# Kernel tuning notes

Measured on AMD Instinct MI355X. Metric: run time of the kernel, lower is better.

Reference implementation:

```python
"""Two-layer conditioned hybrid decoder trunk (causal).

Layer 0 (even): adaLN-modulated pre-RMSNorm -> one combined input projection whose
columns are split between an RG-LRU recurrent group (Griffin) and a stick-breaking
attention group -> concatenation of both group outputs -> one output projection ->
gated residual; then adaLN-modulated conv-gated MLP.
Layer 1 (odd): adaLN-modulated pre-RMSNorm -> sliding-window (128) grouped-query
attention with learned per-head sinks and QK-norm -> gated residual; then the
conv-gated MLP.

Inputs:  x (BATCH, SEQ, D_MODEL) float32, c (BATCH, D_MODEL) float32, parameters.
Output:  (BATCH, SEQ, D_MODEL).
"""
import jax, jax.numpy as jnp
from jax import lax
import numpy as np

D_MODEL = 1024
BATCH = 16
SEQ = 2048
DEPTH = 2

HEAD_DIM = 64
EPS = 1e-6
LRU_WIDTH = D_MODEL // 2
LRU_BLOCKS = 8
LRU_BLOCK = LRU_WIDTH // LRU_BLOCKS
LRU_CONV = 4
LRU_C = 8.0
SB_HEADS = 8
SB_WIDTH = SB_HEADS * HEAD_DIM
Q_BLOCK = 128
N_EVEN_SPLITS = 5
SWA_HEADS = D_MODEL // HEAD_DIM
SWA_KV_HEADS = 4
SWA_GROUP = SWA_HEADS // SWA_KV_HEADS
WINDOW = 128
D_FF = 2816
FFN_CONV = 3
N_EVEN = (DEPTH + 1) // 2
N_ODD = DEPTH // 2


def rms_norm(x, g):
    xf = x.astype(jnp.float32)
    y = xf * lax.rsqrt(jnp.mean(xf * xf, axis=-1, keepdims=True) + EPS)
    return (y * g.astype(jnp.float32)).astype(x.dtype)


def causal_dwconv(x, w, b):
    k_width, ch = w.shape
    y = lax.conv_general_dilated(
        x, w[:, None, :].astype(x.dtype), window_strides=(1,),
        padding=[(k_width - 1, 0)], dimension_numbers=("NWC", "WIO", "NWC"),
        feature_group_count=ch)
    return y + b.astype(x.dtype)


def adaln_params(c, w, b):
    m = jax.nn.silu(c) @ w + b
    return [t[:, None, :] for t in jnp.split(m, 6, axis=-1)]


def rg_lru(x, wa, ba, wx, bx, lam):
    bsz, seq, width = x.shape
    xb = x.reshape(bsz, seq, LRU_BLOCKS, LRU_BLOCK)
    r = jax.nn.sigmoid((jnp.einsum("bsnk,nkj->bsnj", xb, wa).reshape(bsz, seq, width) + ba).astype(jnp.float32))
    i = jax.nn.sigmoid((jnp.einsum("bsnk,nkj->bsnj", xb, wx).reshape(bsz, seq, width) + bx).astype(jnp.float32))
    log_a = -LRU_C * r * jax.nn.softplus(-lam.astype(jnp.float32))
    a = jnp.exp(log_a)
    u = jnp.sqrt(-jnp.expm1(2.0 * log_a)) * (i * x.astype(jnp.float32))

    def combine(e1, e2):
        a1, b1 = e1
        a2, b2 = e2
        return a1 * a2, a2 * b1 + b2

    _, h = lax.associative_scan(combine, (a, u), axis=1)
    return h.astype(x.dtype)


def stick_breaking(q, k, v):
    bsz, seq, heads, dh = q.shape
    nb = seq // Q_BLOCK
    scale = 1.0 / np.sqrt(dh)
    qb = q.reshape(bsz, nb, Q_BLOCK, heads, dh).transpose(1, 0, 3, 2, 4)
    kh = k.transpose(0, 2, 1, 3)
    vh = v.transpose(0, 2, 1, 3)
    kpos = jnp.arange(seq)

    def block(args):
        qi, blk = args
        z = jnp.einsum("bhqd,bhkd->bhqk", qi, kh).astype(jnp.float32) * scale
        qpos = blk * Q_BLOCK + jnp.arange(Q_BLOCK)
        mask = kpos[None, :] < qpos[:, None]
        sp = jnp.where(mask, jax.nn.softplus(z), 0.0)
        rev = lax.cumsum(sp, axis=3, reverse=True)
        w = jnp.exp(jnp.where(mask, z - rev, -jnp.inf))
        return jnp.einsum("bhqk,bhkd->bhqd", w.astype(v.dtype), vh)

    out = lax.map(block, (qb, jnp.arange(nb)))
    return out.transpose(1, 0, 3, 2, 4).reshape(bsz, seq, heads * dh)


def swa_sinks(q, k, v, sinks):
    bsz, seq, _, dh = q.shape
    nb = seq // WINDOW
    scale = 1.0 / np.sqrt(dh)
    qb = q.reshape(bsz, nb, WINDOW, SWA_KV_HEADS, SWA_GROUP, dh)

    def banded(t):
        tb = t.reshape(bsz, nb, WINDOW, SWA_KV_HEADS, dh)
        prev = jnp.concatenate([jnp.zeros_like(tb[:, :1]), tb[:, :-1]], axis=1)
        return jnp.concatenate([prev, tb], axis=2)

    kk, vv = banded(k), banded(v)
    s = jnp.einsum("bnqkgd,bnjkd->bnkgqj", qb, kk).astype(jnp.float32) * scale
    i = jnp.arange(WINDOW)[:, None]
    j = jnp.arange(2 * WINDOW)[None, :]
    band = (j > i) & (j <= i + WINDOW)
    blk = jnp.arange(nb)[:, None, None]
    mask = band[None] & ((j >= WINDOW)[None] | (blk > 0))
    s = jnp.where(mask[None, :, None, None], s, -jnp.inf)
    sink = sinks.astype(jnp.float32).reshape(SWA_KV_HEADS, SWA_GROUP)[None, None, :, :, None, None]
    m = jnp.maximum(jnp.max(s, axis=-1, keepdims=True), sink)
    p = jnp.exp(s - m)
    p = p / (jnp.sum(p, axis=-1, keepdims=True) + jnp.exp(sink - m))
    out = jnp.einsum("bnkgqj,bnjkd->bnqkgd", p.astype(v.dtype), vv)
    return out.reshape(bsz, seq, SWA_HEADS * dh)


def conv_ffn(h, w_gate, w_up, conv_w, conv_b, w_down):
    a = causal_dwconv(h @ w_gate, conv_w, conv_b)
    return (jax.nn.silu(a) * (h @ w_up)) @ w_down


def setup_inputs(seed: int = 0) -> dict:
    key = jax.random.key(seed)
    ks = iter(jax.random.split(key, 40))

    def nrm(shape, scale):
        return jax.random.normal(next(ks), shape, jnp.float32) * scale

    d = D_MODEL
    u = jax.random.uniform(next(ks), (N_EVEN, LRU_WIDTH), jnp.float32, minval=0.9, maxval=0.999)
    a0 = u ** (1.0 / LRU_C)
    lam = jnp.log(a0) - jnp.log1p(-a0)
    return {
        "x": nrm((BATCH, SEQ, d), 1.0),
        "c": nrm((BATCH, d), 1.0),
        "ada_w": nrm((DEPTH, d, 6 * d), 0.5 * d ** -0.5),
        "ada_b": nrm((DEPTH, 6 * d), 0.02),
        "norm_mix_g": 1.0 + nrm((DEPTH, d), 0.02),
        "norm_ffn_g": 1.0 + nrm((DEPTH, d), 0.02),
        "ev_w_in": nrm((N_EVEN, d, N_EVEN_SPLITS * LRU_WIDTH), d ** -0.5),
        "ev_conv_w": nrm((N_EVEN, LRU_CONV, LRU_WIDTH), LRU_CONV ** -0.5),
        "ev_conv_b": nrm((N_EVEN, LRU_WIDTH), 0.02),
        "ev_wa": nrm((N_EVEN, LRU_BLOCKS, LRU_BLOCK, LRU_BLOCK), LRU_BLOCK ** -0.5),
        "ev_ba": nrm((N_EVEN, LRU_WIDTH), 0.02),
        "ev_wx": nrm((N_EVEN, LRU_BLOCKS, LRU_BLOCK, LRU_BLOCK), LRU_BLOCK ** -0.5),
        "ev_bx": nrm((N_EVEN, LRU_WIDTH), 0.02),
        "ev_lam": lam,
        "ev_qn_g": 1.0 + nrm((N_EVEN, HEAD_DIM), 0.02),
        "ev_kn_g": 1.0 + nrm((N_EVEN, HEAD_DIM), 0.02),
        "ev_w_out": nrm((N_EVEN, LRU_WIDTH + SB_WIDTH, d), (LRU_WIDTH + SB_WIDTH) ** -0.5),
        "od_w_in": nrm((N_ODD, d, (SWA_HEADS + 2 * SWA_KV_HEADS) * HEAD_DIM), d ** -0.5),
        "od_qn_g": 1.0 + nrm((N_ODD, HEAD_DIM), 0.02),
        "od_kn_g": 1.0 + nrm((N_ODD, HEAD_DIM), 0.02),
        "od_sinks": nrm((N_ODD, SWA_HEADS), 1.0),
        "od_w_out": nrm((N_ODD, SWA_HEADS * HEAD_DIM, d), (SWA_HEADS * HEAD_DIM) ** -0.5),
        "ffn_w_gate": nrm((DEPTH, d, D_FF), d ** -0.5),
        "ffn_w_up": nrm((DEPTH, d, D_FF), d ** -0.5),
        "ffn_conv_w": nrm((DEPTH, FFN_CONV, D_FF), FFN_CONV ** -0.5),
        "ffn_conv_b": nrm((DEPTH, D_FF), 0.02),
        "ffn_w_down": nrm((DEPTH, D_FF, d), D_FF ** -0.5),
    }


def reference(x, c, ada_w, ada_b, norm_mix_g, norm_ffn_g,
              ev_w_in, ev_conv_w, ev_conv_b, ev_wa, ev_ba, ev_wx, ev_bx, ev_lam,
              ev_qn_g, ev_kn_g, ev_w_out,
              od_w_in, od_qn_g, od_kn_g, od_sinks, od_w_out,
              ffn_w_gate, ffn_w_up, ffn_conv_w, ffn_conv_b, ffn_w_down):
    bsz, seq, _ = x.shape
    for layer in range(DEPTH):
        sh1, sc1, g1, sh2, sc2, g2 = adaln_params(c, ada_w[layer], ada_b[layer])
        h = rms_norm(x, norm_mix_g[layer]) * (1.0 + sc1) + sh1
        if layer % 2 == 0:
            e = layer // 2
            xr, gr, q, k, v = jnp.split(h @ ev_w_in[e], N_EVEN_SPLITS, axis=-1)
            xr = causal_dwconv(xr, ev_conv_w[e], ev_conv_b[e])
            hr = rg_lru(xr, ev_wa[e], ev_ba[e], ev_wx[e], ev_bx[e], ev_lam[e])
            ya = hr * jax.nn.gelu(gr)
            q = rms_norm(q.reshape(bsz, seq, SB_HEADS, HEAD_DIM), ev_qn_g[e])
            k = rms_norm(k.reshape(bsz, seq, SB_HEADS, HEAD_DIM), ev_kn_g[e])
            v = v.reshape(bsz, seq, SB_HEADS, HEAD_DIM)
            yb = stick_breaking(q, k, v)
            mix = jnp.concatenate([ya, yb], axis=-1) @ ev_w_out[e]
        else:
            o = layer // 2
            p = h @ od_w_in[o]
            q_w = SWA_HEADS * HEAD_DIM
            kv_w = SWA_KV_HEADS * HEAD_DIM
            q = rms_norm(p[..., :q_w].reshape(bsz, seq, SWA_HEADS, HEAD_DIM), od_qn_g[o])
            k = rms_norm(p[..., q_w:q_w + kv_w].reshape(bsz, seq, SWA_KV_HEADS, HEAD_DIM), od_kn_g[o])
            v = p[..., q_w + kv_w:].reshape(bsz, seq, SWA_KV_HEADS, HEAD_DIM)
            mix = swa_sinks(q, k, v, od_sinks[o]) @ od_w_out[o]
        x = x + g1 * mix
        h = rms_norm(x, norm_ffn_g[layer]) * (1.0 + sc2) + sh2
        x = x + g2 * conv_ffn(h, ffn_w_gate[layer], ffn_w_up[layer], ffn_conv_w[layer],
                              ffn_conv_b[layer], ffn_w_down[layer])
    return x
```

## Files before the change

### kernel.hip

```cpp
#include <hip/hip_runtime.h>
#include <hip/hip_cooperative_groups.h>
#include <cstdio>
#include <cstdint>
namespace cg = cooperative_groups;

#define LAS __attribute__((address_space(3)))
typedef unsigned short bf16_t;
typedef short bf16x8 __attribute__((ext_vector_type(8)));
typedef short s16x4 __attribute__((ext_vector_type(4)));
typedef float f32x4 __attribute__((ext_vector_type(4)));
typedef float f32x2 __attribute__((ext_vector_type(2)));
typedef float f32x16 __attribute__((ext_vector_type(16)));
typedef unsigned u32x4 __attribute__((ext_vector_type(4)));
typedef unsigned u32x2 __attribute__((ext_vector_type(2)));
typedef __bf16 bf2_t __attribute__((ext_vector_type(2)));

__device__ __forceinline__ unsigned pk2(float lo, float hi) { f32x2 v = {lo, hi}; bf2_t r = __builtin_convertvector(v, bf2_t); return __builtin_bit_cast(unsigned, r); }
__device__ __forceinline__ float bflo(unsigned u) { return __uint_as_float(u << 16); }
__device__ __forceinline__ float bfhi(unsigned u) { return __uint_as_float(u & 0xffff0000u); }
#define LDS_WAIT() asm volatile("s_waitcnt lgkmcnt(0)" ::: "memory")

constexpr int NB = 16, SEQ = 2048, DM = 1024, M = NB * SEQ, FF = 2816;
constexpr float EPS = 1e-6f;
constexpr float LOG2E = 1.4426950408889634f;
constexpr float QSCALE = 0.125f * LOG2E;

constexpr size_t MiB = 1u << 20;
constexpr size_t WS_SSQ1 = 0, WS_SSQ2 = 128 * 1024, WS_SSQ3 = 256 * 1024, WS_ZERO_BYTES = 512 * 1024;
constexpr size_t WS_BAR = 384 * 1024;
constexpr size_t WS_SSQ0 = 512 * 1024;
constexpr size_t WS_MOD = 1 * MiB;
constexpr size_t WS_SHW = 2 * MiB;
constexpr size_t SHW_IN0 = 0, SHW_GU0 = 16 * 2560, SHW_IN1 = SHW_GU0 + 16 * 5632, SHW_GU1 = SHW_IN1 + 16 * 1536;
constexpr size_t WS_HALO = 3 * MiB, WS_FIXP = 15 * MiB, WS_FIXU = 27 * MiB;
constexpr size_t WS_W_IN0 = 40 * MiB, WS_W_OUT0 = 45 * MiB, WS_W_GU0 = 47 * MiB, WS_W_DN0 = 58 * MiB;
constexpr size_t WS_W_IN1 = 64 * MiB, WS_W_OUT1 = 67 * MiB, WS_W_GU1 = 69 * MiB, WS_W_DN1 = 80 * MiB;
constexpr size_t WS_XG = 96 * MiB;
constexpr size_t WS_P = 160 * MiB;
constexpr size_t WS_Y = 320 * MiB;
constexpr size_t WS_ACT = 160 * MiB;
constexpr size_t WS_END = 384 * MiB;

constexpr int LDS_BYTES = 147456;
#ifndef DUP_MASK
#define DUP_MASK 0
#endif

namespace pg8 {
constexpr int BM = 256, BK = 64, HALF = 128, HTB = HALF * BK * 2, STAGE_BYTES = 8 * HTB, NXCD = 8, WGM = 8;
__host__ __device__ __forceinline__ int lds_byte(int r, int c) { const int st = (r >> 4) * 2 + (c >> 5), rr = r & 15, cc = c & 31, ob = rr * 64 + cc * 2; return st * 1024 + (ob ^ (((ob >> 9) & 1) << 5)); }
__host__ __device__ __forceinline__ void stage_rc(int b, int& R, int& C) { const int st = b / 1024, sb = b % 1024, swz = sb ^ (((sb >> 9) & 1) << 5); R = (st >> 1) * 16 + swz / 64; C = (st & 1) * 32 + (swz % 64) / 2; }
struct Unit { int pm, pn; };
struct Gemm { const bf16_t* A; const bf16_t* Bt; int M, N, K; };
struct StaticOrder {
    int nM, nN, nwg, G, c;
    __host__ __device__ void init(int M_, int N_, int G_, int c_) { nM = M_ / BM; nN = N_ / BM; nwg = nM * nN; G = G_; c = c_; }
    __host__ __device__ bool next(int i, Unit& u) const {
        const long L = (long)i * G + c; if (L >= nwg) return false;
        int wgid = (int)L; { const int q = nwg / NXCD, r = nwg % NXCD, xcd = wgid % NXCD, off = wgid / NXCD; wgid = (xcd < r ? xcd * (q + 1) : r * (q + 1) + (xcd - r) * q) + off; }
        const int nig = WGM * nN, gid = wgid / nig, fm = gid * WGM, gsz = (nM - fm) < WGM ? (nM - fm) : WGM;
        u.pm = fm + ((wgid % nig) % gsz); u.pn = (wgid % nig) / gsz; return true;
    }
};

template <class Epi, bool ALIGN_EPI = true, bool SP2 = true>
__device__ __forceinline__ void gemm_phase(LAS unsigned char* lds, const Gemm g, const StaticOrder& S, const Epi& E, const int tid) {
    const int wid = __builtin_amdgcn_readfirstlane(tid >> 6), lane = tid & 63, wr = wid >> 2, wc = wid & 3, fr = lane & 15, fq = lane >> 4;
    const int K = g.K, nt = K / BK;
    unsigned voffA[2];
#pragma unroll
    for (int i = 0; i < 2; ++i) { int R, C; stage_rc(tid * 16 + i * 8192, R, C); voffA[i] = (unsigned)(R * K + C) * 2u; }
    const size_t kstep = (size_t)(BK * 2);
    const size_t hstep = (size_t)HALF * K * 2;
    const size_t tstep = 2 * hstep;
    const unsigned ldsw = (unsigned)wid * 1024u;
    const int aoff = lds_byte(wr * 64 + fr, fq * 8), boff = lds_byte(wc * 32 + fr, fq * 8);
#define PG8_SA(b, h) (((b) * 2 + (h)) * HTB)
#define PG8_SB(b, h) ((4 + (b) * 2 + (h)) * HTB)
#define PG8_STAGE(bufoff, gbase, voff) do { _Pragma("unroll") for (int _i = 0; _i < 2; ++_i) \
        __builtin_amdgcn_global_load_lds((const unsigned*)((const char*)(gbase) + (voff)[_i]), (LAS unsigned*)(lds + (bufoff) + ldsw + _i * 8192), 16, 0, 0); } while (0)
#define PG8_LDA(dst, b, h) do { _Pragma("unroll") for (int m = 0; m < 4; ++m) _Pragma("unroll") for (int k = 0; k < 2; ++k) dst[m][k] = *(const LAS bf16x8*)(lds + PG8_SA(b, h) + aoff + m * 2048 + k * 1024); } while (0)
#define PG8_LDB(dst, b, h) do { _Pragma("unroll") for (int n = 0; n < 2; ++n) _Pragma("unroll") for (int k = 0; k < 2; ++k) dst[n][k] = *(const LAS bf16x8*)(lds + PG8_SB(b, h) + boff + n * 2048 + k * 1024); } while (0)
#define PG8_MMA(ai, bj, At, Bt) do { __builtin_amdgcn_s_setprio(1); _Pragma("unroll") for (int m = 0; m < 4; ++m) _Pragma("unroll") for (int n = 0; n < 2; ++n) _Pragma("unroll") for (int k = 0; k < 2; ++k) \
        acc[ai][bj][m][n] = __builtin_amdgcn_mfma_f32_16x16x32_bf16(Bt[n][k], At[m][k], acc[ai][bj][m][n], 0, 0, 0); __builtin_amdgcn_s_setprio(0); } while (0)
#define PG8_WAIT_V(n) asm volatile("s_waitcnt vmcnt(" #n ")" ::: "memory")
#define PG8_WAIT_L(n) asm volatile("s_waitcnt lgkmcnt(" #n ")" ::: "memory")
#define PG8_BAR __builtin_amdgcn_s_barrier()
#define PG8_SCHED __builtin_amdgcn_sched_barrier(0)
    Unit cur, nxt; int ui = 0;
    if (!S.next(0, cur)) return;
    f32x4 acc[2][2][4][2];
#pragma unroll
    for (int a = 0; a < 2; ++a)
#pragma unroll
        for (int b = 0; b < 2; ++b)
#pragma unroll
            for (int m = 0; m < 4; ++m)
#pragma unroll
                for (int n = 0; n < 2; ++n) acc[a][b][m][n] = (f32x4){0.f, 0.f, 0.f, 0.f};
    bf16x8 At[4][2], B0[2][2], B1[2][2];
    const char* cA = (const char*)g.A + (size_t)cur.pm * tstep; const char* cB = (const char*)g.Bt + (size_t)cur.pn * tstep;
    {
        PG8_STAGE(PG8_SB(0, 0), cB, voffA); PG8_STAGE(PG8_SB(0, 1), cB + hstep, voffA); PG8_STAGE(PG8_SA(0, 0), cA, voffA); PG8_STAGE(PG8_SA(0, 1), cA + hstep, voffA);
        if (wr == 1) PG8_BAR;
        PG8_WAIT_V(2); PG8_BAR;
        PG8_STAGE(PG8_SB(1, 0), cB + kstep, voffA); PG8_STAGE(PG8_SA(1, 0), cA + kstep, voffA); PG8_STAGE(PG8_SB(1, 1), cB + hstep + kstep, voffA);
        PG8_WAIT_V(6); PG8_BAR;
    }
    for (;;) {
        const bool has_next = S.next(ui + 1, nxt);
        const char* nA = has_next ? (const char*)g.A + (size_t)nxt.pm * tstep : cA; const char* nB = has_next ? (const char*)g.Bt + (size_t)nxt.pn * tstep : cB;
        for (int t = 0; t < nt; t += 2) {
            const bool last = (t == nt - 2);
            const char* a1 = cA + (size_t)(t + 1) * kstep;
            const char* a2 = last ? nA : cA + (size_t)(t + 2) * kstep; const char* b2 = last ? nB : cB + (size_t)(t + 2) * kstep;
            const char* a3 = a2 + kstep; const char* b3 = b2 + kstep;
            PG8_LDB(B0, 0, 0); PG8_LDB(B1, 0, 1); PG8_SCHED; PG8_LDA(At, 0, 0); PG8_STAGE(PG8_SA(1, 1), a1 + hstep, voffA);
            PG8_WAIT_V(8); PG8_WAIT_L(0); PG8_BAR; PG8_MMA(0, 0, At, B0); PG8_MMA(0, 1, At, B1); PG8_BAR; PG8_SCHED;
            PG8_LDA(At, 0, 1); PG8_STAGE(PG8_SB(0, 0), b2, voffA); PG8_STAGE(PG8_SB(0, 1), b2 + hstep, voffA); PG8_STAGE(PG8_SA(0, 0), a2, voffA);
            PG8_WAIT_V(8); PG8_WAIT_L(0); PG8_BAR; PG8_MMA(1, 0, At, B0); PG8_MMA(1, 1, At, B1); PG8_BAR; PG8_SCHED;
            PG8_LDB(B0, 1, 0); PG8_LDB(B1, 1, 1); PG8_SCHED; PG8_LDA(At, 1, 0); PG8_STAGE(PG8_SA(0, 1), a2 + hstep, voffA);
            PG8_WAIT_V(8); PG8_WAIT_L(0); PG8_BAR; PG8_MMA(0, 0, At, B0); PG8_MMA(0, 1, At, B1); PG8_BAR; PG8_SCHED;
            PG8_LDA(At, 1, 1); PG8_STAGE(PG8_SB(1, 0), b3, voffA); PG8_STAGE(PG8_SB(1, 1), b3 + hstep, voffA); PG8_STAGE(PG8_SA(1, 0), a3, voffA);
            PG8_WAIT_V(8); PG8_WAIT_L(0); PG8_BAR; PG8_MMA(1, 0, At, B0); PG8_MMA(1, 1, At, B1); PG8_BAR; PG8_SCHED;
        }
        if constexpr (ALIGN_EPI) { if (wr == 0) PG8_BAR; }
        E(acc, cur, wr, wc, fr, fq);
        if (!has_next) break;
#pragma unroll
        for (int a = 0; a < 2; ++a)
#pragma unroll
            for (int b = 0; b < 2; ++b)
#pragma unroll
                for (int m = 0; m < 4; ++m)
#pragma unroll
                    for (int n = 0; n < 2; ++n) acc[a][b][m][n] = (f32x4){0.f, 0.f, 0.f, 0.f};
        cur = nxt; cA = nA; cB = nB; ++ui;
        if constexpr (ALIGN_EPI) { if (wr == 1) PG8_BAR; }
    }
    PG8_WAIT_V(0);
    if constexpr (!ALIGN_EPI) { if (wr == 0) PG8_BAR; }
    PG8_BAR;
#undef PG8_SA
#undef PG8_SB
#undef PG8_STAGE
#undef PG8_LDA
#undef PG8_LDB
#undef PG8_MMA
#undef PG8_WAIT_V
#undef PG8_WAIT_L
#undef PG8_BAR
#undef PG8_SCHED
}
}
using pg8::Unit;


template <int LAYER> struct EpiIn {
    const float* ssq; const float* shw; int N; bf16_t* P; const float* gq; const float* gk;
    __device__ __forceinline__ void operator()(const f32x4 (&acc)[2][2][4][2], const Unit& u, int wr, int wc, int fr, int fq) const {
        const int b = u.pm >> 3;
        bf16_t* base; int ld, col0, mode;
        if (LAYER == 0) { const int region = u.pn >> 1; base = P + (size_t)region * M * 512; ld = 512; col0 = (u.pn & 1) * 256; mode = region == 2 ? 1 : (region == 3 ? 2 : 0); }
        else {
            if (u.pn < 4) { base = P; ld = 1024; col0 = u.pn * 256; mode = 1; }
            else if (u.pn == 4) { base = P + (size_t)M * 1024; ld = 256; col0 = 0; mode = 2; }
            else { base = P + (size_t)M * 1024 + (size_t)M * 256; ld = 256; col0 = 0; mode = 0; }
        }
        const float* bias = shw + (size_t)b * N + u.pn * 256 + wc * 32 + 4 * fq;
        f32x4 bv[2][2];
#pragma unroll
        for (int bj = 0; bj < 2; ++bj)
#pragma unroll
            for (int n = 0; n < 2; ++n) bv[bj][n] = *(const f32x4*)(bias + bj * 128 + n * 16);
        if (mode == 0) {
#pragma unroll
            for (int ai = 0; ai < 2; ++ai)
#pragma unroll
                for (int m = 0; m < 4; ++m) {
                    const int row = u.pm * 256 + ai * 128 + wr * 64 + m * 16 + fr;
                    const float rs = rsqrtf(ssq[row] * (1.0f / 1024.0f) + EPS);
                    bf16_t* rp = base + (size_t)row * ld + col0 + wc * 32 + 4 * fq;
#pragma unroll
                    for (int bj = 0; bj < 2; ++bj)
#pragma unroll
                        for (int n = 0; n < 2; ++n) { const f32x4 v = acc[ai][bj][m][n] * rs + bv[bj][n]; u32x2 w; w.x = pk2(v[0], v[1]); w.y = pk2(v[2], v[3]); *(u32x2*)(rp + bj * 128 + n * 16) = w; }
                }
        } else {
            const float* gn = (mode == 1) ? gq : gk; const float sc = (mode == 1) ? QSCALE : 1.0f;
            f32x4 gv[2][2];
#pragma unroll
            for (int bj = 0; bj < 2; ++bj)
#pragma unroll
                for (int n = 0; n < 2; ++n) gv[bj][n] = *(const f32x4*)(gn + 32 * bj + 16 * n + 4 * fq) * sc;
#pragma unroll
            for (int ai = 0; ai < 2; ++ai)
#pragma unroll
                for (int m = 0; m < 4; ++m) {
                    const int row = u.pm * 256 + ai * 128 + wr * 64 + m * 16 + fr;
                    const float rs = rsqrtf(ssq[row] * (1.0f / 1024.0f) + EPS);
                    f32x4 v[2][2]; float ss = 0.f;
#pragma unroll
                    for (int bj = 0; bj < 2; ++bj)
#pragma unroll
                        for (int n = 0; n < 2; ++n) { v[bj][n] = acc[ai][bj][m][n] * rs + bv[bj][n]; const f32x4 q = v[bj][n] * v[bj][n]; ss += (q[0] + q[1]) + (q[2] + q[3]); }
                    ss += __shfl_xor(ss, 16); ss += __shfl_xor(ss, 32);
                    const float hr = rsqrtf(ss * (1.0f / 64.0f) + EPS);
                    bf16_t* rp = base + (size_t)row * ld + col0 + 64 * wc + 4 * fq;
#pragma unroll
                    for (int bj = 0; bj < 2; ++bj)
#pragma unroll
                        for (int n = 0; n < 2; ++n) { const f32x4 o = v[bj][n] * hr * gv[bj][n]; u32x2 w; w.x = pk2(o[0], o[1]); w.y = pk2(o[2], o[3]); *(u32x2*)(rp + 32 * bj + 16 * n) = w; }
                }
        }
    }
};

template <bool LAST> struct EpiRes {
    const float* xin; float* xout; const float* gate; const float* ng; const float* nsc; bf16_t* xg; float* ssq;
    __device__ __forceinline__ void operator()(const f32x4 (&acc)[2][2][4][2], const Unit& u, int wr, int wc, int fr, int fq) const {
        const int b = u.pm >> 3;
        const int col = u.pn * 256 + wc * 32 + 4 * fq;
        f32x4 gt[2][2], gm[2][2];
#pragma unroll
        for (int bj = 0; bj < 2; ++bj)
#pragma unroll
            for (int n = 0; n < 2; ++n) {
                gt[bj][n] = *(const f32x4*)(gate + (size_t)b * 6144 + col + bj * 128 + n * 16);
                if (!LAST) gm[bj][n] = *(const f32x4*)(ng + col + bj * 128 + n * 16) * (*(const f32x4*)(nsc + (size_t)b * 6144 + col + bj * 128 + n * 16) + 1.0f);
            }
#pragma unroll
        for (int ai = 0; ai < 2; ++ai)
#pragma unroll
            for (int m = 0; m < 4; ++m) {
                const int row = u.pm * 256 + ai * 128 + wr * 64 + m * 16 + fr;
                const size_t off = (size_t)row * 1024 + col;
                float s = 0.f;
#pragma unroll
                for (int bj = 0; bj < 2; ++bj)
#pragma unroll
                    for (int n = 0; n < 2; ++n) {
                        const f32x4 xi = *(const f32x4*)(xin + off + bj * 128 + n * 16);
                        const f32x4 v = xi + gt[bj][n] * acc[ai][bj][m][n];
                        *(f32x4*)(xout + off + bj * 128 + n * 16) = v;
                        if (!LAST) {
                            const f32x4 q = v * v; s += (q[0] + q[1]) + (q[2] + q[3]);
                            const f32x4 o = v * gm[bj][n]; u32x2 w; w.x = pk2(o[0], o[1]); w.y = pk2(o[2], o[3]); *(u32x2*)(xg + off + bj * 128 + n * 16) = w;
                        }
                    }
                if (!LAST) { s += __shfl_xor(s, 16); s += __shfl_xor(s, 32); if (fq == 0) unsafeAtomicAdd(ssq + row, s); }
            }
    }
};

__device__ __forceinline__ f32x4 silu4(f32x4 a) {
    f32x4 r;
#pragma unroll
    for (int e = 0; e < 4; ++e) r[e] = a[e] * __builtin_amdgcn_rcpf(1.0f + __builtin_amdgcn_exp2f(-a[e] * LOG2E));
    return r;
}
template <int N_> __device__ __forceinline__ f32x4 ror4(f32x4 v) {
    f32x4 r;
#pragma unroll
    for (int e = 0; e < 4; ++e) r[e] = __int_as_float(__builtin_amdgcn_update_dpp(0, __float_as_int(v[e]), 0x120 + N_, 0xf, 0xf, false));
    return r;
}
struct EpiGU {
    const float* ssq; const float* shw; const float* cw; const float* cbias; bf16_t* act; float* halo; float* fixp; float* fixu;
    __device__ __forceinline__ void operator()(const f32x4 (&acc)[2][2][4][2], const Unit& u, int wr, int wc, int fr, int fq) const {
        const int b = u.pm >> 3;
        const int fcol = u.pn * 128 + wc * 32 + 4 * fq;
        const float* bias = shw + (size_t)b * 5632 + u.pn * 256 + wc * 32 + 4 * fq;
#pragma unroll
        for (int n = 0; n < 2; ++n) {
            const f32x4 bg = *(const f32x4*)(bias + n * 16), bu = *(const f32x4*)(bias + 128 + n * 16);
            const f32x4 w0 = *(const f32x4*)(cw + fcol + n * 16), w1 = *(const f32x4*)(cw + FF + fcol + n * 16), w2 = *(const f32x4*)(cw + 2 * FF + fcol + n * 16);
            const f32x4 cb = *(const f32x4*)(cbias + fcol + n * 16);
#pragma unroll
            for (int ai = 0; ai < 2; ++ai) {
                const int gs = u.pm * 4 + ai * 2 + wr;
                f32x4 p1 = (f32x4){0.f, 0.f, 0.f, 0.f}, p2 = p1;
#pragma unroll
                for (int m = 0; m < 4; ++m) {
                    const int row = gs * 64 + m * 16 + fr;
                    const float rs = rsqrtf(ssq[row] * (1.0f / 1024.0f) + EPS);
                    const f32x4 g = acc[ai][0][m][n] * rs + bg;
                    const f32x4 up = acc[ai][1][m][n] * rs + bu;
                    const f32x4 c1 = ror4<1>(g), c2 = ror4<2>(g);
                    const f32x4 g1 = fr >= 1 ? c1 : p1;
                    const f32x4 g2 = fr >= 2 ? c2 : p2;
                    if (m == 0 && fr < 2) {
                        f32x4 pp = w2 * g + cb; if (fr == 1) pp = pp + w1 * g1;
                        const size_t fo = ((size_t)gs * 2 + fr) * FF + fcol + n * 16;
                        *(f32x4*)(fixp + fo) = pp; *(f32x4*)(fixu + fo) = up;
                    } else {
                        const f32x4 a = w2 * g + w1 * g1 + w0 * g2 + cb;
                        const f32x4 o = silu4(a) * up;
                        u32x2 w; w.x = pk2(o[0], o[1]); w.y = pk2(o[2], o[3]);
                        *(u32x2*)(act + (size_t)row * FF + fcol + n * 16) = w;
                    }
                    if (m == 3 && fr >= 14) *(f32x4*)(halo + ((size_t)gs * 2 + (fr - 14)) * FF + fcol + n * 16) = g;
                    p1 = c1; p2 = c2;
                }
            }
        }
    }
};

#define MFMA32(a, b, c) __builtin_amdgcn_mfma_f32_32x32x16_bf16((a), (b), (c), 0, 0, 0)
__device__ __forceinline__ int crow(int i, int h) { return (i & 3) + 8 * (i >> 2) + 4 * h; }
__device__ __forceinline__ bf16x8 pack8(float a0, float a1, float a2, float a3, float a4, float a5, float a6, float a7) {
    u32x4 p; p.x = pk2(a0, a1); p.y = pk2(a2, a3); p.z = pk2(a4, a5); p.w = pk2(a6, a7); return __builtin_bit_cast(bf16x8, p);
}
__device__ __forceinline__ bf16x8 tr8(const LAS unsigned char* p_lo, int hi_off) {
    const s16x4 lo = __builtin_amdgcn_ds_read_tr16_b64_v4i16((LAS s16x4*)p_lo);
    const s16x4 hi = __builtin_amdgcn_ds_read_tr16_b64_v4i16((LAS s16x4*)(p_lo + hi_off));
    return __builtin_shufflevector(lo, hi, 0, 1, 2, 3, 4, 5, 6, 7);
}

constexpr int KSTR = 144, VSTR = 192, KBUF = 64 * KSTR, VBUF = 64 * VSTR, SB_VOFF = 2 * KBUF, SB_FLAG = SB_VOFF + 2 * VBUF;
__device__ __forceinline__ void sb_unit(LAS unsigned char* lds, const bf16_t* Q, const bf16_t* K, const bf16_t* V, bf16_t* Y, int b, int h, int qb, int tid, int wid, int lane) {
    const int r = lane & 31, hh = lane >> 5;
    const int q0 = qb * 256, qw0 = q0 + 32 * wid, qblk = qw0 >> 5;
    const size_t rowbase = (size_t)b * SEQ;
    bf16x8 qf[4];
    { const bf16_t* qp = Q + (rowbase + qw0 + r) * 512 + h * 64 + 8 * hh;
#pragma unroll
      for (int s = 0; s < 4; ++s) qf[s] = *(const bf16x8*)(qp + 16 * s); }
    f32x16 O0, O1;
#pragma unroll
    for (int i = 0; i < 16; ++i) { O0[i] = 0.f; O1[i] = 0.f; }
    float carry = 0.f;
    const int nkt = 4 * qb + 4;
    const int srow = tid >> 3, spc = tid & 7;
    const bf16_t* kg = K + (rowbase + srow) * 512 + h * 64 + spc * 8;
    const bf16_t* vg = V + (rowbase + srow) * 512 + h * 64 + spc * 8;
    LAS unsigned* flags = (LAS unsigned*)(lds + SB_FLAG);
    __syncthreads();
    u32x4 kreg = *(const u32x4*)(kg + (size_t)(nkt - 1) * 64 * 512), vreg = *(const u32x4*)(vg + (size_t)(nkt - 1) * 64 * 512);
    *(LAS u32x4*)(lds + srow * KSTR + spc * 16) = kreg; *(LAS u32x4*)(lds + SB_VOFF + srow * VSTR + spc * 16) = vreg;
    __syncthreads();
    int cur = 0;
    const int q4 = (lane & 15) >> 2, p4 = lane & 3, blk = (lane >> 4) & 1;
    const int vlane_off = (4 * hh + q4) * VSTR + 8 * (4 * blk + p4);
    for (int kt = nkt - 1; kt >= 0; --kt) {
        if (kt > 0) { kreg = *(const u32x4*)(kg + (size_t)(kt - 1) * 64 * 512); vreg = *(const u32x4*)(vg + (size_t)(kt - 1) * 64 * 512); }
        const LAS unsigned char* kb_ = lds + cur * KBUF; const LAS unsigned char* vb_ = lds + SB_VOFF + cur * VBUF;
        bool wdone = __all(carry >= 160.0f);
        if (!wdone) {
#pragma unroll
            for (int kb = 1; kb >= 0; --kb) {
                const int kb32 = 2 * kt + kb;
                if (kb32 <= qblk) {
                    const bool diag = (kb32 == qblk);
                    f32x16 z;
#pragma unroll
                    for (int i = 0; i < 16; ++i) z[i] = 0.f;
#pragma unroll
                    for (int s = 0; s < 4; ++s) { const bf16x8 a = *(const LAS bf16x8*)(kb_ + (32 * kb + r) * KSTR + 32 * s + 16 * hh); z = MFMA32(a, qf[s], z); }
                    float sp[16];
#pragma unroll
                    for (int i = 0; i < 16; ++i) {
                        const float e = __builtin_amdgcn_exp2f(z[i]);
                        float v = __builtin_amdgcn_logf(1.0f + e);
                        if (diag && !(crow(i, hh) < r)) v = 0.f;
                        sp[i] = v;
                    }
                    float G[4], Gp[4];
#pragma unroll
                    for (int g = 0; g < 4; ++g) { G[g] = (sp[4 * g] + sp[4 * g + 1]) + (sp[4 * g + 2] + sp[4 * g + 3]); Gp[g] = __shfl_xor(G[g], 32); }
                    float suf = carry; float w[16];
#pragma unroll
                    for (int g = 3; g >= 0; --g) {
                        float run = suf + (hh == 0 ? Gp[g] : 0.f);
#pragma unroll
                        for (int i = 4 * g + 3; i >= 4 * g; --i) {
                            run += sp[i];
                            float wv = __builtin_amdgcn_exp2f(z[i] - run);
                            if (diag && !(crow(i, hh) < r)) wv = 0.f;
                            w[i] = wv;
                        }
                        suf += G[g] + Gp[g];
                    }
                    carry = suf;
#pragma unroll
                    for (int s = 0; s < 2; ++s) {
                        const bf16x8 pf = pack8(w[8 * s], w[8 * s + 1], w[8 * s + 2], w[8 * s + 3], w[8 * s + 4], w[8 * s + 5], w[8 * s + 6], w[8 * s + 7]);
                        const LAS unsigned char* vp = vb_ + (32 * kb + 16 * s) * VSTR + vlane_off;
                        const bf16x8 a0 = tr8(vp, 8 * VSTR), a1 = tr8(vp + 64, 8 * VSTR);
                        O0 = MFMA32(a0, pf, O0); O1 = MFMA32(a1, pf, O1);
                    }
                }
            }
            wdone = __all(carry >= 160.0f);
        }
        if (kt > 0) { *(LAS u32x4*)(lds + (cur ^ 1) * KBUF + srow * KSTR + spc * 16) = kreg; *(LAS u32x4*)(lds + SB_VOFF + (cur ^ 1) * VBUF + srow * VSTR + spc * 16) = vreg; }
        if (lane == 0) flags[(kt & 1) * 8 + wid] = wdone ? 1u : 0u;
        __syncthreads();
        unsigned alld = 1u;
#pragma unroll
        for (int w8 = 0; w8 < 8; ++w8) alld &= flags[(kt & 1) * 8 + w8];
        if (alld) break;
        cur ^= 1;
    }
    bf16_t* yp = Y + (rowbase + qw0 + r) * 1024 + 512 + h * 64 + 4 * hh;
#pragma unroll
    for (int g = 0; g < 4; ++g) {
        u32x2 w0; w0.x = pk2(O0[4 * g], O0[4 * g + 1]); w0.y = pk2(O0[4 * g + 2], O0[4 * g + 3]); *(u32x2*)(yp + 8 * g) = w0;
        u32x2 w1; w1.x = pk2(O1[4 * g], O1[4 * g + 1]); w1.y = pk2(O1[4 * g + 2], O1[4 * g + 3]); *(u32x2*)(yp + 32 + 8 * g) = w1;
    }
}

constexpr int SW_VOFF = 192 * KSTR;
__device__ __forceinline__ void swa_unit(LAS unsigned char* lds, const bf16_t* Q, const bf16_t* K, const bf16_t* V, const float* sinks, bf16_t* Y, int b, int kvh, int qc, int tid, int wid, int lane) {
    const int r = lane & 31, hh = lane >> 5;
    const int head = 4 * kvh + (wid >> 1), qsub = wid & 1;
    const int qw0 = 64 * qc + 32 * qsub;
    const size_t rowbase = (size_t)b * SEQ;
    const int kbase = 64 * qc - 128;
    __syncthreads();
#pragma unroll
    for (int it = 0; it < 3; ++it) {
        const int idx = tid + it * 512, srow = idx >> 3, spc = idx & 7, kpos = kbase + srow;
        u32x4 kv = (u32x4){0u, 0u, 0u, 0u}, vv = (u32x4){0u, 0u, 0u, 0u};
        if (kpos >= 0) { kv = *(const u32x4*)(K + (rowbase + kpos) * 256 + kvh * 64 + spc * 8); vv = *(const u32x4*)(V + (rowbase + kpos) * 256 + kvh * 64 + spc * 8); }
        *(LAS u32x4*)(lds + srow * KSTR + spc * 16) = kv; *(LAS u32x4*)(lds + SW_VOFF + srow * VSTR + spc * 16) = vv;
    }
    bf16x8 qf[4];
    { const bf16_t* qp = Q + (rowbase + qw0 + r) * 1024 + head * 64 + 8 * hh;
#pragma unroll
      for (int s = 0; s < 4; ++s) qf[s] = *(const bf16x8*)(qp + 16 * s); }
    __syncthreads();
    f32x16 O0, O1;
#pragma unroll
    for (int i = 0; i < 16; ++i) { O0[i] = 0.f; O1[i] = 0.f; }
    float mrun = sinks[head] * LOG2E, lsum = (hh == 0) ? 1.0f : 0.0f;
    const int q4 = (lane & 15) >> 2, p4 = lane & 3, blk = (lane >> 4) & 1;
    const int vlane_off = (4 * hh + q4) * VSTR + 8 * (4 * blk + p4);
#pragma unroll
    for (int j = 0; j < 5; ++j) {
        const int rb = qsub + j;
        const int key0 = kbase + 32 * rb;
        if (key0 >= 0) {
            f32x16 z;
#pragma unroll
            for (int i = 0; i < 16; ++i) z[i] = 0.f;
#pragma unroll
            for (int s = 0; s < 4; ++s) { const bf16x8 a = *(const LAS bf16x8*)(lds + (32 * rb + r) * KSTR + 32 * s + 16 * hh); z = MFMA32(a, qf[s], z); }
            float bm = -3.0e38f;
#pragma unroll
            for (int i = 0; i < 16; ++i) {
                bool valid = true;
                if (j == 0) valid = (crow(i, hh) > r);
                if (j == 4) valid = (crow(i, hh) <= r);
                if (!valid) z[i] = -3.0e38f;
                bm = fmaxf(bm, z[i]);
            }
            bm = fmaxf(bm, __shfl_xor(bm, 32));
            const float mnew = fmaxf(mrun, bm);
            const float alpha = __builtin_amdgcn_exp2f(mrun - mnew);
            mrun = mnew;
            float w[16]; float ps = 0.f;
#pragma unroll
            for (int i = 0; i < 16; ++i) { w[i] = __builtin_amdgcn_exp2f(z[i] - mnew); ps += w[i]; }
            lsum = lsum * alpha + ps;
#pragma unroll
            for (int i = 0; i < 16; ++i) { O0[i] *= alpha; O1[i] *= alpha; }
#pragma unroll
            for (int s = 0; s < 2; ++s) {
                const bf16x8 pf = pack8(w[8 * s], w[8 * s + 1], w[8 * s + 2], w[8 * s + 3], w[8 * s + 4], w[8 * s + 5], w[8 * s + 6], w[8 * s + 7]);
                const LAS unsigned char* vp = lds + SW_VOFF + (32 * rb + 16 * s) * VSTR + vlane_off;
                const bf16x8 a0 = tr8(vp, 8 * VSTR), a1 = tr8(vp + 64, 8 * VSTR);
                O0 = MFMA32(a0, pf, O0); O1 = MFMA32(a1, pf, O1);
            }
        }
    }
    lsum += __shfl_xor(lsum, 32);
    const float inv = 1.0f / lsum;
    bf16_t* yp = Y + (rowbase + qw0 + r) * 1024 + head * 64 + 4 * hh;
#pragma unroll
    for (int g = 0; g < 4; ++g) {
        u32x2 w0; w0.x = pk2(O0[4 * g] * inv, O0[4 * g + 1] * inv); w0.y = pk2(O0[4 * g + 2] * inv, O0[4 * g + 3] * inv); *(u32x2*)(yp + 8 * g) = w0;
        u32x2 w1; w1.x = pk2(O1[4 * g] * inv, O1[4 * g + 1] * inv); w1.y = pk2(O1[4 * g + 2] * inv, O1[4 * g + 3] * inv); *(u32x2*)(yp + 32 + 8 * g) = w1;
    }
}

constexpr int XCS = 68;
struct LruArgs { const bf16_t* XR; const bf16_t* GR; bf16_t* Y; const float* convw; const float* convb; const float* wa; const float* ba; const float* wx; const float* bx; const float* lam; };
__device__ __forceinline__ void lru_item(LAS unsigned char* lds, const LruArgs& A, int item, int tid, int wid, int lane) {
    const int b = item >> 4, n = (item >> 1) & 7, half = item & 1;
    const int r = lane & 31, hh = lane >> 5;
    const int co = lane & 7, tsub = lane >> 3;
    const size_t rowbase = (size_t)b * SEQ;
    LAS float* xcw = (LAS float*)(lds + wid * (32 * XCS * 4));
    LAS float* exch = (LAS float*)(lds + 8 * (32 * XCS * 4));
    float cw[4][8], cbv[8];
#pragma unroll
    for (int k = 0; k < 4; ++k)
#pragma unroll
        for (int j = 0; j < 8; ++j) cw[k][j] = A.convw[k * 512 + 64 * n + 8 * co + j];
#pragma unroll
    for (int j = 0; j < 8; ++j) cbv[j] = A.convb[64 * n + 8 * co + j];
    bf16x8 waf[4], wxf[4];
#pragma unroll
    for (int s = 0; s < 4; ++s) {
        float ta[8], tx[8];
#pragma unroll
        for (int j = 0; j < 8; ++j) { const int idx = (n * 64 + 16 * s + 8 * hh + j) * 64 + 32 * half + r; ta[j] = A.wa[idx]; tx[j] = A.wx[idx]; }
        waf[s] = pack8(ta[0], ta[1], ta[2], ta[3], ta[4], ta[5], ta[6], ta[7]);
        wxf[s] = pack8(tx[0], tx[1], tx[2], tx[3], tx[4], tx[5], tx[6], tx[7]);
    }
    const int c = 64 * n + 32 * half + r;
    const float ba_c = A.ba[c], bx_c = A.bx[c];
    const float lam_c = A.lam[c];
    const float spl2 = 8.0f * (fmaxf(-lam_c, 0.f) + log1pf(expf(-fabsf(lam_c)))) * LOG2E;
    __syncthreads();
    float hin = 0.f;
    for (int pass = 0; pass < 2; ++pass) {
        float hstate = hin, Aw = 1.0f;
        for (int blk = 0; blk < 8; ++blk) {
            const int tb = 256 * wid + 32 * blk;
#pragma unroll
            for (int p = 0; p < 4; ++p) {
                const int tl = 8 * p + tsub, t = tb + tl;
                float av[8];
#pragma unroll
                for (int j = 0; j < 8; ++j) av[j] = cbv[j];
#pragma unroll
                for (int k = 0; k < 4; ++k) {
                    const int tt = t - 3 + k;
                    if (tt >= 0) {
                        const u32x4 raw = *(const u32x4*)(A.XR + (rowbase + tt) * 512 + 64 * n + 8 * co);
                        av[0] += cw[k][0] * bflo(raw.x); av[1] += cw[k][1] * bfhi(raw.x); av[2] += cw[k][2] * bflo(raw.y); av[3] += cw[k][3] * bfhi(raw.y);
                        av[4] += cw[k][4] * bflo(raw.z); av[5] += cw[k][5] * bfhi(raw.z); av[6] += cw[k][6] * bflo(raw.w); av[7] += cw[k][7] * bfhi(raw.w);
                    }
                }
                *(LAS f32x4*)(xcw + tl * XCS + 8 * co) = (f32x4){av[0], av[1], av[2], av[3]};
                *(LAS f32x4*)(xcw + tl * XCS + 8 * co + 4) = (f32x4){av[4], av[5], av[6], av[7]};
            }
            LDS_WAIT();
            f32x16 R, I;
#pragma unroll
            for (int i = 0; i < 16; ++i) { R[i] = 0.f; I[i] = 0.f; }
#pragma unroll
            for (int s = 0; s < 4; ++s) {
                const f32x4 a0 = *(const LAS f32x4*)(xcw + r * XCS + 16 * s + 8 * hh), a1 = *(const LAS f32x4*)(xcw + r * XCS + 16 * s + 8 * hh + 4);
                const bf16x8 af = pack8(a0[0], a0[1], a0[2], a0[3], a1[0], a1[1], a1[2], a1[3]);
                R = MFMA32(af, waf[s], R); I = MFMA32(af, wxf[s], I);
            }
            float av_[16], uv_[16];
#pragma unroll
            for (int i = 0; i < 16; ++i) {
                const float xcf = xcw[crow(i, hh) * XCS + 32 * half + r];
                const float rr = __builtin_amdgcn_rcpf(1.0f + __builtin_amdgcn_exp2f(-(R[i] + ba_c) * LOG2E));
                const float ii = __builtin_amdgcn_rcpf(1.0f + __builtin_amdgcn_exp2f(-(I[i] + bx_c) * LOG2E));
                const float la2 = -rr * spl2;
                const float a = __builtin_amdgcn_exp2f(la2);
                const float y = la2 * (2.0f / LOG2E);
                const float om = (y > -0.25f) ? -y * (1.0f + y * (0.5f + y * ((1.0f / 6.0f) + y * ((1.0f / 24.0f) + y * (1.0f / 120.0f))))) : 1.0f - a * a;
                av_[i] = a; uv_[i] = sqrtf(om) * ii * xcf;
            }
            asm volatile("" ::: "memory");
            float Ag[4], Bg[4], pA[4], pB[4];
#pragma unroll
            for (int g = 0; g < 4; ++g) {
                Ag[g] = (av_[4 * g] * av_[4 * g + 1]) * (av_[4 * g + 2] * av_[4 * g + 3]);
                Bg[g] = ((uv_[4 * g] * av_[4 * g + 1] + uv_[4 * g + 1]) * av_[4 * g + 2] + uv_[4 * g + 2]) * av_[4 * g + 3] + uv_[4 * g + 3];
                pA[g] = __shfl_xor(Ag[g], 32); pB[g] = __shfl_xor(Bg[g], 32);
            }
            float hcur = hstate, start[4];
#pragma unroll
            for (int g = 0; g < 4; ++g) {
                const float A0 = hh == 0 ? Ag[g] : pA[g], B0 = hh == 0 ? Bg[g] : pB[g];
                const float A1 = hh == 0 ? pA[g] : Ag[g], B1 = hh == 0 ? pB[g] : Bg[g];
                const float s0 = hcur; hcur = A0 * hcur + B0;
                const float s1 = hcur; hcur = A1 * hcur + B1;
                start[g] = hh == 0 ? s0 : s1; Aw *= A0 * A1;
            }
            if (pass == 1) {
#pragma unroll
                for (int g = 0; g < 4; ++g) {
                    float hv = start[g];
#pragma unroll
                    for (int i = 4 * g; i < 4 * g + 4; ++i) {
                        hv = av_[i] * hv + uv_[i];
                        const size_t row = rowbase + tb + crow(i, hh);
                        const float gv = bflo((unsigned)A.GR[row * 512 + c]);
                        const float yy = 0.7978845608028654f * (gv + 0.044715f * gv * gv * gv);
                        const float ge = gv * __builtin_amdgcn_rcpf(1.0f + __builtin_amdgcn_exp2f(-2.0f * LOG2E * yy));
                        A.Y[row * 1024 + c] = (bf16_t)(pk2(hv * ge, 0.f) & 0xffffu);
                    }
                }
            }
            hstate = hcur;
        }
        if (pass == 0) {
            if (hh == 0) { exch[(wid * 32 + r) * 2] = Aw; exch[(wid * 32 + r) * 2 + 1] = hstate; }
            __syncthreads();
            hin = 0.f;
            for (int w8 = 0; w8 < wid; ++w8) hin = exch[(w8 * 32 + r) * 2] * hin + exch[(w8 * 32 + r) * 2 + 1];
        }
    }
}

__device__ __forceinline__ float wave_sum(float v) {
#pragma unroll
    for (int o = 1; o < 64; o <<= 1) v += __shfl_xor(v, o);
    return v;
}
__device__ __forceinline__ int headperm(int n) { return (n & ~255) | (((n >> 5) & 1) << 7) | (((n >> 6) & 3) << 5) | (n & 31); }
__device__ __forceinline__ void transpose_item(const float* W, int N, bf16_t* WT, int K, int dst_row0, int k0, int n0, LAS float* scr, int lane) {
    float tv[32];
#pragma unroll
    for (int i = 0; i < 32; ++i) { const int kk = 2 * i + (lane >> 5); tv[i] = W[(size_t)(k0 + kk) * N + n0 + (lane & 31)]; }
#pragma unroll
    for (int i = 0; i < 32; ++i) { const int kk = 2 * i + (lane >> 5); scr[kk * 33 + (lane & 31)] = tv[i]; }
    LDS_WAIT();
    const int c8 = lane & 7;
#pragma unroll
    for (int j = 0; j < 4; ++j) { const int n = (lane >> 3) + 8 * j; const LAS float* s = scr + (8 * c8) * 33 + n;
        u32x4 o; o.x = pk2(s[0 * 33], s[1 * 33]); o.y = pk2(s[2 * 33], s[3 * 33]); o.z = pk2(s[4 * 33], s[5 * 33]); o.w = pk2(s[6 * 33], s[7 * 33]);
        *(u32x4*)(WT + (size_t)(dst_row0 + n) * K + k0 + 8 * c8) = o; }
    LDS_WAIT();
}


#define XB_TMO      128
#define XB_XCNT(j)  (256  + 64 * (j))
#define XB_XSUB(j)  (1280 + 64 * (j))
#define XB_XGEN(j)  (2304 + 64 * (j))
#define XB_TOP      3328
#define XB_TOPGEN   3392
#define XCD_BAR_WORDS 3456
#define XB_SPIN_CAP (1u << 20)
__device__ __forceinline__ unsigned xb_ld(unsigned* p)              { return __hip_atomic_load(p, __ATOMIC_RELAXED, __HIP_MEMORY_SCOPE_AGENT); }
__device__ __forceinline__ unsigned xb_add(unsigned* p, unsigned v) { return __hip_atomic_fetch_add(p, v, __ATOMIC_RELAXED, __HIP_MEMORY_SCOPE_AGENT); }
__device__ __forceinline__ unsigned xb_xcc_id() { return (unsigned)__builtin_amdgcn_s_getreg((3 << 11) | 20) & 0xFu; }
#define XB_SPIN(cond, bar) do { unsigned _sp = 0; while (cond) { __builtin_amdgcn_s_sleep(1); \
    if ((++_sp & 255u) == 0u) { if (xb_ld(&(bar)[XB_TMO])) break; if (_sp > XB_SPIN_CAP) { atomicAdd(&(bar)[XB_TMO], 1u); break; } } } } while (0)
struct XcdBarrier { unsigned* bar; unsigned x; volatile LAS unsigned* st; };
__device__ __forceinline__ void xcd_barrier_complete(unsigned* bar, unsigned x, unsigned& nloc, unsigned& nx) {
    const unsigned G = gridDim.x * gridDim.y * gridDim.z;
    unsigned sum, cnt, mine, sp = 0u;
    for (;;) {
        sum = 0u; cnt = 0u; mine = 0u;
#pragma unroll
        for (unsigned j = 0; j < 16; ++j) { const unsigned c = xb_ld(&bar[XB_XCNT(j)]); sum += c; cnt += (c > 0u) ? 1u : 0u; mine = (j == x) ? c : mine; }
        if (sum == G) break;
        __builtin_amdgcn_s_sleep(1);
        if ((++sp & 255u) == 0u) { if (xb_ld(&bar[XB_TMO])) break; if (sp > XB_SPIN_CAP) { atomicAdd(&bar[XB_TMO], 1u); break; } }
    }
    nloc = mine > 0u ? mine : 1u; nx = cnt > 0u ? cnt : 1u;
}
__device__ __forceinline__ void xcd_barrier(const XcdBarrier& b, const bool leader) {
    asm volatile("s_waitcnt vmcnt(0)" ::: "memory");
    __syncthreads();
    if (leader) {
        unsigned* bar = b.bar;
        __builtin_amdgcn_s_waitcnt(0);
        unsigned nloc = b.st[0], nx = b.st[1];
        if (nloc == 0u) { xcd_barrier_complete(bar, b.x, nloc, nx); b.st[0] = nloc; b.st[1] = nx; }
        const unsigned old = xb_add(&bar[XB_XSUB(b.x)], 1u);
        const unsigned gen = old / nloc;
        if (old + 1u == (gen + 1u) * nloc) {
            __builtin_amdgcn_fence(__ATOMIC_RELEASE, "agent");
            asm volatile("s_waitcnt vmcnt(0)" ::: "memory");
            const unsigned og = xb_add(&bar[XB_TOP], 1u);
            const unsigned tg = og / nx;
            if (og + 1u == (tg + 1u) * nx) xb_add(&bar[XB_TOPGEN], 1u);
            else XB_SPIN(xb_ld(&bar[XB_TOPGEN]) == tg, bar);
            __builtin_amdgcn_fence(__ATOMIC_ACQUIRE, "agent");
            xb_add(&bar[XB_XGEN(b.x)], 1u);
            asm volatile("s_waitcnt vmcnt(0)" ::: "memory");
        } else {
            XB_SPIN(xb_ld(&bar[XB_XGEN(b.x)]) == gen, bar);
            __builtin_amdgcn_fence(__ATOMIC_ACQUIRE, "agent");
            asm volatile("s_waitcnt vmcnt(0)" ::: "memory");
        }
    }
    __syncthreads();
}

struct Args { const float* in[27]; float* out; unsigned char* ws; };

__global__ void __launch_bounds__(512, 2) fwd_mega(Args args) {
    extern __shared__ __attribute__((aligned(16))) unsigned char lds_raw[];
    LAS unsigned char* lds = (LAS unsigned char*)lds_raw;
    cg::grid_group grid = cg::this_grid();
#define GSYNC_CG() do { grid.sync(); } while (0)
#define GSYNC() do { int l_; asm volatile("v_mbcnt_lo_u32_b32 %0, -1, 0\n\tv_mbcnt_hi_u32_b32 %0, -1, %0" : "=v"(l_)); xcd_barrier(xbar, wid_s == 0 && l_ == 0); } while (0)
    const int G = gridDim.x, bid = blockIdx.x, NGW = G * 8;
    const int wid_s = __builtin_amdgcn_readfirstlane((int)threadIdx.x >> 6);
    XcdBarrier xbar;
    {
        volatile LAS unsigned* st = (volatile LAS unsigned*)(lds + 139264);
        if (threadIdx.x < 4) st[threadIdx.x] = 0u;
        __syncthreads();
        xbar.bar = (unsigned*)(args.ws + WS_BAR); xbar.x = xb_xcc_id(); xbar.st = st;
        if (threadIdx.x == 0) (void)xb_add(&xbar.bar[XB_XCNT(xbar.x)], 1u);
    }
#define PHASE_IDS int lane_; asm volatile("v_mbcnt_lo_u32_b32 %0, -1, 0\n\tv_mbcnt_hi_u32_b32 %0, -1, %0" : "=v"(lane_)); const int lane = lane_ & 63; const int wid = wid_s; const int tid = wid * 64 + lane; const int gw = bid * 8 + wid; (void)gw;
    unsigned char* ws = args.ws;
    const float* x = args.in[0]; const float* cc = args.in[1]; const float* ada_w = args.in[2]; const float* ada_b = args.in[3];
    const float* norm_mix_g = args.in[4]; const float* norm_ffn_g = args.in[5];
    float* MOD = (float*)(ws + WS_MOD); float* SHW = (float*)(ws + WS_SHW);
    float* SSQ0 = (float*)(ws + WS_SSQ0); float* SSQ1 = (float*)(ws + WS_SSQ1); float* SSQ2 = (float*)(ws + WS_SSQ2); float* SSQ3 = (float*)(ws + WS_SSQ3);
    bf16_t* XG = (bf16_t*)(ws + WS_XG); bf16_t* PB = (bf16_t*)(ws + WS_P); bf16_t* YB = (bf16_t*)(ws + WS_Y); bf16_t* ACT = (bf16_t*)(ws + WS_ACT);
    float* HALO = (float*)(ws + WS_HALO); float* FIXP = (float*)(ws + WS_FIXP); float* FIXU = (float*)(ws + WS_FIXU);
    bf16_t* W_IN0 = (bf16_t*)(ws + WS_W_IN0); bf16_t* W_OUT0 = (bf16_t*)(ws + WS_W_OUT0); bf16_t* W_GU0 = (bf16_t*)(ws + WS_W_GU0); bf16_t* W_DN0 = (bf16_t*)(ws + WS_W_DN0);
    bf16_t* W_IN1 = (bf16_t*)(ws + WS_W_IN1); bf16_t* W_OUT1 = (bf16_t*)(ws + WS_W_OUT1); bf16_t* W_GU1 = (bf16_t*)(ws + WS_W_GU1); bf16_t* W_DN1 = (bf16_t*)(ws + WS_W_DN1);

    for (int item = bid; item < 256; item += G) {
        PHASE_IDS
        const int l = item >> 7, chunk = item & 127;
        LAS float* sl = (LAS float*)lds;
        LAS float* part = (LAS float*)(lds + 65536);
        __syncthreads();
        for (int idx = tid; idx < 16384; idx += 512) { const float v = cc[idx]; sl[idx] = v / (1.0f + __expf(-v)); }
        __syncthreads();
        float acc[16];
#pragma unroll
        for (int bb = 0; bb < 16; ++bb) acc[bb] = 0.f;
        const int colc = chunk * 48 + (lane < 48 ? lane : 47);
        const float* Wp = ada_w + (size_t)l * 1024 * 6144 + colc;
        for (int k = 128 * wid; k < 128 * wid + 128; k += 16) {
            float wv[16];
#pragma unroll
            for (int j = 0; j < 16; ++j) wv[j] = Wp[(size_t)(k + j) * 6144];
#pragma unroll
            for (int j4 = 0; j4 < 4; ++j4)
#pragma unroll
                for (int bb = 0; bb < 16; ++bb) { const f32x4 s4 = *(const LAS f32x4*)(sl + bb * 1024 + k + 4 * j4); acc[bb] += (s4[0] * wv[4 * j4] + s4[1] * wv[4 * j4 + 1]) + (s4[2] * wv[4 * j4 + 2] + s4[3] * wv[4 * j4 + 3]); }
        }
#pragma unroll
        for (int bb = 0; bb < 16; ++bb) part[(wid * 16 + bb) * 64 + lane] = acc[bb];
        __syncthreads();
        for (int o = tid; o < 1024; o += 512) {
            const int bb = o >> 6, cl = o & 63;
            if (cl < 48) {
                float sacc = ada_b[l * 6144 + chunk * 48 + cl];
#pragma unroll
                for (int w8 = 0; w8 < 8; ++w8) sacc += part[(w8 * 16 + bb) * 64 + cl];
                MOD[((size_t)l * 16 + bb) * 6144 + chunk * 48 + cl] = sacc;
            }
        }
        __syncthreads();
    }
    {
        PHASE_IDS
        LAS float* scr = (LAS float*)(lds + wid * 16384);
        constexpr int NITEMS = 1280 + 512 + 3 * 1408 + 768 + 512 + 3 * 1408;
        for (int it = gw; it < NITEMS; it += NGW) {
            int rI = it; const float* W; int N, K; bf16_t* WT; int mapk;
            if (rI < 1280) { W = args.in[6]; N = 2560; K = 1024; WT = W_IN0; mapk = 1; }
            else if ((rI -= 1280) < 512) { W = args.in[16]; N = 1024; K = 1024; WT = W_OUT0; mapk = 0; }
            else if ((rI -= 512) < 1408) { W = args.in[22]; N = FF; K = 1024; WT = W_GU0; mapk = 3; }
            else if ((rI -= 1408) < 1408) { W = args.in[23]; N = FF; K = 1024; WT = W_GU0; mapk = 4; }
            else if ((rI -= 1408) < 1408) { W = args.in[26]; N = 1024; K = FF; WT = W_DN0; mapk = 0; }
            else if ((rI -= 1408) < 768) { W = args.in[17]; N = 1536; K = 1024; WT = W_IN1; mapk = 2; }
            else if ((rI -= 768) < 512) { W = args.in[21]; N = 1024; K = 1024; WT = W_OUT1; mapk = 0; }
            else if ((rI -= 512) < 1408) { W = args.in[22] + (size_t)1024 * FF; N = FF; K = 1024; WT = W_GU1; mapk = 3; }
            else if ((rI -= 1408) < 1408) { W = args.in[23] + (size_t)1024 * FF; N = FF; K = 1024; WT = W_GU1; mapk = 4; }
            else { rI -= 1408; W = args.in[26] + (size_t)FF * 1024; N = 1024; K = FF; WT = W_DN1; mapk = 0; }
            const int nblk = N / 32, kb = rI / nblk, nb = rI % nblk, k0 = 64 * kb, n0 = 32 * nb;
            int d0 = n0;
            if (mapk == 1) { const int region = n0 >> 9; if (region == 2 || region == 3) d0 = headperm(n0); }
            else if (mapk == 2) { if (n0 < 1280) d0 = headperm(n0); }
            else if (mapk == 3) d0 = 256 * (n0 >> 7) + (n0 & 127);
            else if (mapk == 4) d0 = 256 * (n0 >> 7) + 128 + (n0 & 127);
            transpose_item(W, N, WT, K, d0, k0, n0, scr, lane);
        }
    }
    GSYNC_CG();

    {
    PHASE_IDS
    for (int m0 = gw; m0 < M; m0 += 2 * NGW) {
        const int m1 = (m0 + NGW < M) ? m0 + NGW : m0;
        f32x4 v[2][4], gm[2][4];
#pragma unroll
        for (int rr = 0; rr < 2; ++rr) {
            const int m = rr ? m1 : m0; const int bb = m >> 11;
            const f32x4* xr = (const f32x4*)(x + (size_t)m * 1024) + lane;
            const f32x4* gp = (const f32x4*)norm_mix_g + lane;
            const f32x4* sp = (const f32x4*)(MOD + (size_t)bb * 6144 + 1024) + lane;
#pragma unroll
            for (int j = 0; j < 4; ++j) { v[rr][j] = xr[64 * j]; gm[rr][j] = gp[64 * j] * (sp[64 * j] + 1.0f); }
        }
#pragma unroll
        for (int rr = 0; rr < 2; ++rr) {
            const int m = rr ? m1 : m0;
            u32x2* op = (u32x2*)(XG + (size_t)m * 1024) + lane;
            float sacc = 0.f;
#pragma unroll
            for (int j = 0; j < 4; ++j) {
                const f32x4 q = v[rr][j] * v[rr][j]; sacc += (q[0] + q[1]) + (q[2] + q[3]);
                const f32x4 o = v[rr][j] * gm[rr][j]; u32x2 w; w.x = pk2(o[0], o[1]); w.y = pk2(o[2], o[3]); op[64 * j] = w;
            }
            sacc = wave_sum(sacc);
            if (lane == 0) SSQ0[m] = sacc;
        }
    }
    for (int gi = 0; gi < 4; ++gi) {
        const bf16_t* Wt; int N; const float* shp; float* outp;
        if (gi == 0) { Wt = W_IN0; N = 2560; shp = MOD; outp = SHW + SHW_IN0; }
        else if (gi == 1) { Wt = W_GU0; N = 5632; shp = MOD + 3 * 1024; outp = SHW + SHW_GU0; }
        else if (gi == 2) { Wt = W_IN1; N = 1536; shp = MOD + (size_t)16 * 6144; outp = SHW + SHW_IN1; }
        else { Wt = W_GU1; N = 5632; shp = MOD + (size_t)16 * 6144 + 3 * 1024; outp = SHW + SHW_GU1; }
        LAS float* shl = (LAS float*)lds;
        __syncthreads();
        for (int idx = tid; idx < 16384; idx += 512) shl[idx] = shp[(size_t)(idx >> 10) * 6144 + (idx & 1023)];
        __syncthreads();
        for (int p = gw; p < N; p += NGW) {
            asm volatile("" ::: "memory");
            const u32x4 r0 = *(const u32x4*)(Wt + (size_t)p * 1024 + 8 * lane), r1 = *(const u32x4*)(Wt + (size_t)p * 1024 + 512 + 8 * lane);
            float wv[16];
            wv[0] = bflo(r0.x); wv[1] = bfhi(r0.x); wv[2] = bflo(r0.y); wv[3] = bfhi(r0.y); wv[4] = bflo(r0.z); wv[5] = bfhi(r0.z); wv[6] = bflo(r0.w); wv[7] = bfhi(r0.w);
            wv[8] = bflo(r1.x); wv[9] = bfhi(r1.x); wv[10] = bflo(r1.y); wv[11] = bfhi(r1.y); wv[12] = bflo(r1.z); wv[13] = bfhi(r1.z); wv[14] = bflo(r1.w); wv[15] = bfhi(r1.w);
            float d[16];
#pragma unroll
            for (int bb = 0; bb < 16; ++bb) {
                const LAS float* sb_ = shl + bb * 1024 + 8 * lane;
                const f32x4 s0 = *(const LAS f32x4*)(sb_), s1 = *(const LAS f32x4*)(sb_ + 4), s2 = *(const LAS f32x4*)(sb_ + 512), s3 = *(const LAS f32x4*)(sb_ + 516);
                d[bb] = (wv[0] * s0[0] + wv[1] * s0[1]) + (wv[2] * s0[2] + wv[3] * s0[3]) + (wv[4] * s1[0] + wv[5] * s1[1]) + (wv[6] * s1[2] + wv[7] * s1[3])
                      + (wv[8] * s2[0] + wv[9] * s2[1]) + (wv[10] * s2[2] + wv[11] * s2[3]) + (wv[12] * s3[0] + wv[13] * s3[1]) + (wv[14] * s3[2] + wv[15] * s3[3]);
            }
            const bool h5 = (lane & 32) != 0, h4 = (lane & 16) != 0, h3 = (lane & 8) != 0, h2 = (lane & 4) != 0;
            float e8[8], e4[4], e2[2];
#pragma unroll
            for (int j = 0; j < 8; ++j) { const float snd = h5 ? d[j] : d[j + 8], kp = h5 ? d[j + 8] : d[j]; e8[j] = kp + __shfl_xor(snd, 32); }
#pragma unroll
            for (int j = 0; j < 4; ++j) { const float snd = h4 ? e8[j] : e8[j + 4], kp = h4 ? e8[j + 4] : e8[j]; e4[j] = kp + __shfl_xor(snd, 16); }
#pragma unroll
            for (int j = 0; j < 2; ++j) { const float snd = h3 ? e4[j] : e4[j + 2], kp = h3 ? e4[j + 2] : e4[j]; e2[j] = kp + __shfl_xor(snd, 8); }
            float tot; { const float snd = h2 ? e2[0] : e2[1], kp = h2 ? e2[1] : e2[0]; tot = kp + __shfl_xor(snd, 4); }
            tot += __shfl_xor(tot, 2); tot += __shfl_xor(tot, 1);
            const int bsel = (h5 ? 8 : 0) + (h4 ? 4 : 0) + (h3 ? 2 : 0) + (h2 ? 1 : 0);
            if ((lane & 3) == 0) outp[(size_t)bsel * N + p] = tot;
        }
    }
    }
    GSYNC();

    pg8::StaticOrder S;
    {
        PHASE_IDS
        pg8::Gemm g{XG, W_IN0, M, 2560, 1024}; S.init(M, 2560, G, bid);
        EpiIn<0> E{SSQ0, SHW + SHW_IN0, 2560, PB, args.in[14], args.in[15]};
        pg8::gemm_phase<EpiIn<0>>(lds, g, S, E, tid);
    }
    GSYNC();

    {
        const bf16_t* XR = PB; const bf16_t* GR = PB + (size_t)M * 512; const bf16_t* Qb = PB + (size_t)2 * M * 512; const bf16_t* Kb = PB + (size_t)3 * M * 512; const bf16_t* Vb = PB + (size_t)4 * M * 512;
        PHASE_IDS
        LruArgs LA{XR, GR, YB, args.in[7], args.in[8], args.in[9], args.in[10], args.in[11], args.in[12], args.in[13]};
        for (int rep = 0; rep < ((DUP_MASK & 1) ? 2 : 1); ++rep) {
        for (int item = bid; item < 256; item += G) lru_item(lds, LA, item, tid, wid, lane);
        for (int u = bid; u < 1024; u += G) {
            const int rr = u >> 8, i = u & 255, hi = i >> 7, bh = i & 127;
            int qb;
            if (rr == 0) qb = hi ? 6 : 7; else if (rr == 1) qb = hi ? 5 : 4; else if (rr == 2) qb = hi ? 2 : 3; else qb = hi ? 1 : 0;
            sb_unit(lds, Qb, Kb, Vb, YB, bh >> 3, bh & 7, qb, tid, wid, lane);
        }
        }
    }
    GSYNC();

    {
        PHASE_IDS
        pg8::Gemm g{YB, W_OUT0, M, 1024, 1024}; S.init(M, 1024, G, bid);
        EpiRes<false> E{x, args.out, MOD + 2 * 1024, norm_ffn_g, MOD + 4 * 1024, XG, SSQ1};
        pg8::gemm_phase<EpiRes<false>>(lds, g, S, E, tid);
    }
    GSYNC();

    for (int layer = 0; layer < 2; ++layer) {
        if (layer == 1) {
            {
                PHASE_IDS
                pg8::Gemm g{XG, W_IN1, M, 1536, 1024}; S.init(M, 1536, G, bid);
                EpiIn<1> E{SSQ2, SHW + SHW_IN1, 1536, PB, args.in[18], args.in[19]};
                pg8::gemm_phase<EpiIn<1>>(lds, g, S, E, tid);
            }
            GSYNC();
            {
                const bf16_t* Qb = PB; const bf16_t* Kb = PB + (size_t)M * 1024; const bf16_t* Vb = Kb + (size_t)M * 256;
                PHASE_IDS
                for (int u = bid; u < 2048; u += G) { const int qc = u & 31, kvh = (u >> 5) & 3, bb = u >> 7; swa_unit(lds, Qb, Kb, Vb, args.in[20], YB, bb, kvh, qc, tid, wid, lane); }
            }
            GSYNC();
            {
                PHASE_IDS
                pg8::Gemm g{YB, W_OUT1, M, 1024, 1024}; S.init(M, 1024, G, bid);
                EpiRes<false> E{args.out, args.out, MOD + (size_t)16 * 6144 + 2 * 1024, norm_ffn_g + 1024, MOD + (size_t)16 * 6144 + 4 * 1024, XG, SSQ3};
                pg8::gemm_phase<EpiRes<false>>(lds, g, S, E, tid);
            }
            GSYNC();
        }
        {
            PHASE_IDS
            pg8::Gemm g{XG, layer ? W_GU1 : W_GU0, M, 5632, 1024}; S.init(M, 5632, G, bid);
            EpiGU E{layer ? SSQ3 : SSQ1, SHW + (layer ? SHW_GU1 : SHW_GU0), args.in[24] + (size_t)layer * 3 * FF, args.in[25] + (size_t)layer * FF, ACT, HALO, FIXP, FIXU};
            for (int rep = 0; rep < ((DUP_MASK & 2) ? 2 : 1); ++rep) pg8::gemm_phase<EpiGU>(lds, g, S, E, tid);
        }
        GSYNC();
        {
            PHASE_IDS
            const float* cw = args.in[24] + (size_t)layer * 3 * FF;
            for (int idx = bid * 512 + tid; idx < 512 * 2 * 704; idx += G * 512) {
                const int c4 = idx % 704, sr = idx / 704, s = sr & 1, gs = sr >> 1;
                const size_t fo = ((size_t)gs * 2 + s) * FF + 4 * c4;
                f32x4 a = *(const f32x4*)(FIXP + fo); const f32x4 up = *(const f32x4*)(FIXU + fo);
                if ((gs & 31) != 0) {
                    const f32x4 h1 = *(const f32x4*)(HALO + ((size_t)(gs - 1) * 2 + 1) * FF + 4 * c4);
                    const f32x4 w0 = *(const f32x4*)(cw + 4 * c4);
                    if (s == 0) { const f32x4 h2 = *(const f32x4*)(HALO + ((size_t)(gs - 1) * 2) * FF + 4 * c4); const f32x4 w1 = *(const f32x4*)(cw + FF + 4 * c4); a = a + w1 * h1 + w0 * h2; }
                    else a = a + w0 * h1;
                }
                const f32x4 o = silu4(a) * up; u32x2 w; w.x = pk2(o[0], o[1]); w.y = pk2(o[2], o[3]);
                *(u32x2*)(ACT + (size_t)(gs * 64 + s) * FF + 4 * c4) = w;
            }
        }
        GSYNC();
        if (layer == 0) {
            PHASE_IDS
            pg8::Gemm g{ACT, W_DN0, M, 1024, FF}; S.init(M, 1024, G, bid);
            EpiRes<false> E{args.out, args.out, MOD + 5 * 1024, norm_mix_g + 1024, MOD + (size_t)16 * 6144 + 1 * 1024, XG, SSQ2};
            pg8::gemm_phase<EpiRes<false>>(lds, g, S, E, tid);
            GSYNC();
        } else {
            PHASE_IDS
            pg8::Gemm g{ACT, W_DN1, M, 1024, FF}; S.init(M, 1024, G, bid);
            EpiRes<true> E{args.out, args.out, MOD + (size_t)16 * 6144 + 5 * 1024, nullptr, nullptr, nullptr, nullptr};
            pg8::gemm_phase<EpiRes<true>>(lds, g, S, E, tid);
        }
    }
}

extern "C" void kernel_launch(void* const* d_in, const int* in_sizes, int n_in, void* d_out, int out_size, void* d_ws, size_t ws_size, hipStream_t stream) {
    static int grid = 0;
    if (grid == 0) {
        if (n_in != 27 || out_size != M * DM || ws_size < WS_END) { fprintf(stderr, "kernel_launch: unexpected shapes (n_in %d out %d ws %zu)\n", n_in, out_size, ws_size); grid = -1; return; }
        int dev = 0, cus = 0, per_cu = 0;
        (void)hipGetDevice(&dev);
        (void)hipDeviceGetAttribute(&cus, hipDeviceAttributeMultiprocessorCount, dev);
        (void)hipFuncSetAttribute((const void*)fwd_mega, hipFuncAttributeMaxDynamicSharedMemorySize, LDS_BYTES);
        (void)hipOccupancyMaxActiveBlocksPerMultiprocessor(&per_cu, (const void*)fwd_mega, 512, LDS_BYTES);
        (void)hipGetLastError();
        grid = cus;
        if (per_cu < 1) fprintf(stderr, "kernel_launch: occupancy query says %d blocks/CU\n", per_cu);
    }
    if (grid < 0) return;
    (void)hipMemsetAsync(d_ws, 0, WS_ZERO_BYTES, stream);
    Args a{};
    for (int i = 0; i < 27; ++i) a.in[i] = (const float*)d_in[i];
    a.out = (float*)d_out; a.ws = (unsigned char*)d_ws;
    void* kargs[] = {&a};
    hipError_t e = hipLaunchCooperativeKernel((const void*)fwd_mega, dim3(grid), dim3(512), kargs, LDS_BYTES, stream);
    if (e != hipSuccess) fprintf(stderr, "cooperative launch failed: %s (grid %d)\n", hipGetErrorString(e), grid);
}
```

Baseline: 2.191 ms.

## Store intermediate residual stream in bf16 and streamline epilogue addressing

The residual stream between layers is now kept in a bf16 scratch buffer (XS) instead of round-tripping fp32 through the output. This halves the residual read/write traffic in the out-projection and down-projection epilogues, at the cost of rounding the residual to bf16 between sublayers. The epilogues also precompute the per-row rsqrt values, use 32-bit byte offsets for addressing, and replace __shfl_xor with explicit ds_bpermute. DUP_MASK-gated duplicate-phase loops for timing experiments are added but stay off by default.

```diff
diff --git a/kernel.hip b/kernel.hip
--- a/kernel.hip
+++ b/kernel.hip
@@ -19,6 +19,7 @@
 __device__ __forceinline__ float bflo(unsigned u) { return __uint_as_float(u << 16); }
 __device__ __forceinline__ float bfhi(unsigned u) { return __uint_as_float(u & 0xffff0000u); }
 #define LDS_WAIT() asm volatile("s_waitcnt lgkmcnt(0)" ::: "memory")
+__device__ __forceinline__ float sx(float v, int mask, int lane) { return __int_as_float(__builtin_amdgcn_ds_bpermute((lane ^ mask) << 2, __float_as_int(v))); }
 
 constexpr int NB = 16, SEQ = 2048, DM = 1024, M = NB * SEQ, FF = 2816;
 constexpr float EPS = 1e-6f;
@@ -39,7 +40,8 @@
 constexpr size_t WS_P = 160 * MiB;
 constexpr size_t WS_Y = 320 * MiB;
 constexpr size_t WS_ACT = 160 * MiB;
-constexpr size_t WS_END = 384 * MiB;
+constexpr size_t WS_XS = 384 * MiB;
+constexpr size_t WS_END = 448 * MiB;
 
 constexpr int LDS_BYTES = 147456;
 #ifndef DUP_MASK
@@ -156,10 +158,16 @@
 using pg8::Unit;
 
 
+#define GLD4(base, boff) (*(const f32x4*)((const char*)(base) + (unsigned)(boff)))
+#define GST4(base, boff, v) (*(f32x4*)((char*)(base) + (unsigned)(boff)) = (v))
+#define GST2(base, boff, v) (*(u32x2*)((char*)(base) + (unsigned)(boff)) = (v))
+#define GLD1(base, boff) (*(const float*)((const char*)(base) + (unsigned)(boff)))
+
 template <int LAYER> struct EpiIn {
     const float* ssq; const float* shw; int N; bf16_t* P; const float* gq; const float* gk;
-    __device__ __forceinline__ void operator()(const f32x4 (&acc)[2][2][4][2], const Unit& u, int wr, int wc, int fr, int fq) const {
-        const int b = u.pm >> 3;
+    __device__ __forceinline__ void operator()(const f32x4 (&acc)[2][2][4][2], const Unit& u, int wr, int wc, int fr_in, int fq_in) const {
+        int fr = fr_in, fq = fq_in; asm volatile("" : "+v"(fr), "+v"(fq));
+        const int b = u.pm >> 3; const int lane_e = fq * 16 + fr;
         bf16_t* base; int ld, col0, mode;
         if (LAYER == 0) { const int region = u.pn >> 1; base = P + (size_t)region * M * 512; ld = 512; col0 = (u.pn & 1) * 256; mode = region == 2 ? 1 : (region == 3 ? 2 : 0); }
         else {
@@ -167,24 +175,36 @@
             else if (u.pn == 4) { base = P + (size_t)M * 1024; ld = 256; col0 = 0; mode = 2; }
             else { base = P + (size_t)M * 1024 + (size_t)M * 256; ld = 256; col0 = 0; mode = 0; }
         }
-        const float* bias = shw + (size_t)b * N + u.pn * 256 + wc * 32 + 4 * fq;
+        const float* bias = shw + (size_t)b * N + u.pn * 256;
+        const unsigned boff = (unsigned)(wc * 32 + 4 * fq) * 4u;
         f32x4 bv[2][2];
 #pragma unroll
         for (int bj = 0; bj < 2; ++bj)
 #pragma unroll
-            for (int n = 0; n < 2; ++n) bv[bj][n] = *(const f32x4*)(bias + bj * 128 + n * 16);
+            for (int n = 0; n < 2; ++n) bv[bj][n] = GLD4(bias, boff + (bj * 128 + n * 16) * 4);
+        const int row0 = u.pm * 256 + wr * 64 + fr;
+        float rsv[2][4];
+#pragma unroll
+        for (int ai = 0; ai < 2; ++ai)
+#pragma unroll
+            for (int m = 0; m < 4; ++m) rsv[ai][m] = GLD1(ssq, (unsigned)row0 * 4u + (ai * 128 + m * 16) * 4);
+#pragma unroll
+        for (int ai = 0; ai < 2; ++ai)
+#pragma unroll
+            for (int m = 0; m < 4; ++m) rsv[ai][m] = rsqrtf(rsv[ai][m] * (1.0f / 1024.0f) + EPS);
+        const unsigned ldb = (unsigned)ld * 2u;
         if (mode == 0) {
+            const unsigned o0 = (unsigned)row0 * ldb + (unsigned)(col0 + wc * 32 + 4 * fq) * 2u;
 #pragma unroll
             for (int ai = 0; ai < 2; ++ai)
 #pragma unroll
                 for (int m = 0; m < 4; ++m) {
-                    const int row = u.pm * 256 + ai * 128 + wr * 64 + m * 16 + fr;
-                    const float rs = rsqrtf(ssq[row] * (1.0f / 1024.0f) + EPS);
-                    bf16_t* rp = base + (size_t)row * ld + col0 + wc * 32 + 4 * fq;
+                    const float rs = rsv[ai][m];
+                    const unsigned ro = o0 + (unsigned)(ai * 128 + m * 16) * ldb;
 #pragma unroll
                     for (int bj = 0; bj < 2; ++bj)
 #pragma unroll
-                        for (int n = 0; n < 2; ++n) { const f32x4 v = acc[ai][bj][m][n] * rs + bv[bj][n]; u32x2 w; w.x = pk2(v[0], v[1]); w.y = pk2(v[2], v[3]); *(u32x2*)(rp + bj * 128 + n * 16) = w; }
+                        for (int n = 0; n < 2; ++n) { const f32x4 v = acc[ai][bj][m][n] * rs + bv[bj][n]; u32x2 w; w.x = pk2(v[0], v[1]); w.y = pk2(v[2], v[3]); GST2(base, ro + (bj * 128 + n * 16) * 2, w); }
                 }
         } else {
             const float* gn = (mode == 1) ? gq : gk; const float sc = (mode == 1) ? QSCALE : 1.0f;
@@ -192,64 +212,84 @@
 #pragma unroll
             for (int bj = 0; bj < 2; ++bj)
 #pragma unroll
-                for (int n = 0; n < 2; ++n) gv[bj][n] = *(const f32x4*)(gn + 32 * bj + 16 * n + 4 * fq) * sc;
+                for (int n = 0; n < 2; ++n) gv[bj][n] = GLD4(gn, (unsigned)(4 * fq) * 4u + (32 * bj + 16 * n) * 4) * sc;
+            const unsigned o0 = (unsigned)row0 * ldb + (unsigned)(col0 + 64 * wc + 4 * fq) * 2u;
 #pragma unroll
             for (int ai = 0; ai < 2; ++ai)
 #pragma unroll
                 for (int m = 0; m < 4; ++m) {
-                    const int row = u.pm * 256 + ai * 128 + wr * 64 + m * 16 + fr;
-                    const float rs = rsqrtf(ssq[row] * (1.0f / 1024.0f) + EPS);
+                    const float rs = rsv[ai][m];
                     f32x4 v[2][2]; float ss = 0.f;
 #pragma unroll
                     for (int bj = 0; bj < 2; ++bj)
 #pragma unroll
                         for (int n = 0; n < 2; ++n) { v[bj][n] = acc[ai][bj][m][n] * rs + bv[bj][n]; const f32x4 q = v[bj][n] * v[bj][n]; ss += (q[0] + q[1]) + (q[2] + q[3]); }
-                    ss += __shfl_xor(ss, 16); ss += __shfl_xor(ss, 32);
+                    ss += sx(ss, 16, lane_e); ss += sx(ss, 32, lane_e);
                     const float hr = rsqrtf(ss * (1.0f / 64.0f) + EPS);
-                    bf16_t* rp = base + (size_t)row * ld + col0 + 64 * wc + 4 * fq;
+                    const unsigned ro = o0 + (unsigned)(ai * 128 + m * 16) * ldb;
 #pragma unroll
                     for (int bj = 0; bj < 2; ++bj)
 #pragma unroll
-                        for (int n = 0; n < 2; ++n) { const f32x4 o = v[bj][n] * hr * gv[bj][n]; u32x2 w; w.x = pk2(o[0], o[1]); w.y = pk2(o[2], o[3]); *(u32x2*)(rp + 32 * bj + 16 * n) = w; }
+                        for (int n = 0; n < 2; ++n) { const f32x4 o = v[bj][n] * hr * gv[bj][n]; u32x2 w; w.x = pk2(o[0], o[1]); w.y = pk2(o[2], o[3]); GST2(base, ro + (32 * bj + 16 * n) * 2, w); }
                 }
         }
     }
 };
 
-template <bool LAST> struct EpiRes {
-    const float* xin; float* xout; const float* gate; const float* ng; const float* nsc; bf16_t* xg; float* ssq;
-    __device__ __forceinline__ void operator()(const f32x4 (&acc)[2][2][4][2], const Unit& u, int wr, int wc, int fr, int fq) const {
-        const int b = u.pm >> 3;
+#define GLD2(base, boff) (*(const u32x2*)((const char*)(base) + (unsigned)(boff)))
+template <bool IN_F32, bool OUT_F32, bool LAST> struct EpiRes {
+    const void* xin; void* xout; const float* gate; const float* ng; const float* nsc; bf16_t* xg; float* ssq;
+    __device__ __forceinline__ void operator()(const f32x4 (&acc)[2][2][4][2], const Unit& u, int wr, int wc, int fr_in, int fq_in) const {
+        int fr = fr_in, fq = fq_in; asm volatile("" : "+v"(fr), "+v"(fq));
+        const int b = u.pm >> 3; const int lane_e = fq * 16 + fr; (void)lane_e;
         const int col = u.pn * 256 + wc * 32 + 4 * fq;
+        const float* gtp = gate + (size_t)b * 6144; const float* nsp = LAST ? gate : nsc + (size_t)b * 6144;
         f32x4 gt[2][2], gm[2][2];
 #pragma unroll
         for (int bj = 0; bj < 2; ++bj)
 #pragma unroll
             for (int n = 0; n < 2; ++n) {
-                gt[bj][n] = *(const f32x4*)(gate + (size_t)b * 6144 + col + bj * 128 + n * 16);
-                if (!LAST) gm[bj][n] = *(const f32x4*)(ng + col + bj * 128 + n * 16) * (*(const f32x4*)(nsc + (size_t)b * 6144 + col + bj * 128 + n * 16) + 1.0f);
-            }
-#pragma unroll
-        for (int ai = 0; ai < 2; ++ai)
-#pragma unroll
-            for (int m = 0; m < 4; ++m) {
-                const int row = u.pm * 256 + ai * 128 + wr * 64 + m * 16 + fr;
-                const size_t off = (size_t)row * 1024 + col;
+                const unsigned co = (unsigned)col * 4u + (bj * 128 + n * 16) * 4;
+                gt[bj][n] = GLD4(gtp, co);
+                if (!LAST) gm[bj][n] = GLD4(ng, co) * (GLD4(nsp, co) + 1.0f);
+            }
+        const int row0 = u.pm * 256 + wr * 64 + fr;
+        const unsigned e0 = (unsigned)row0 * 1024u + (unsigned)col;
+#pragma unroll
+        for (int hb = 0; hb < 4; ++hb) {
+            const int ai = hb >> 1;
+            f32x4 xi[2][2][2];
+#pragma unroll
+            for (int mm = 0; mm < 2; ++mm)
+#pragma unroll
+                for (int bj = 0; bj < 2; ++bj)
+#pragma unroll
+                    for (int n = 0; n < 2; ++n) {
+                        const unsigned eo = e0 + (unsigned)((ai * 128 + ((hb & 1) * 2 + mm) * 16) * 1024 + bj * 128 + n * 16);
+                        if (IN_F32) xi[mm][bj][n] = GLD4(xin, eo * 4u);
+                        else { const u32x2 r2 = GLD2(xin, eo * 2u); xi[mm][bj][n] = (f32x4){bflo(r2.x), bfhi(r2.x), bflo(r2.y), bfhi(r2.y)}; }
+                    }
+#pragma unroll
+            for (int mm = 0; mm < 2; ++mm) {
+                const int m = (hb & 1) * 2 + mm;
+                const unsigned ro = e0 + (unsigned)((ai * 128 + m * 16) * 1024);
                 float s = 0.f;
 #pragma unroll
                 for (int bj = 0; bj < 2; ++bj)
 #pragma unroll
                     for (int n = 0; n < 2; ++n) {
-                        const f32x4 xi = *(const f32x4*)(xin + off + bj * 128 + n * 16);
-                        const f32x4 v = xi + gt[bj][n] * acc[ai][bj][m][n];
-                        *(f32x4*)(xout + off + bj * 128 + n * 16) = v;
+                        const f32x4 v = xi[mm][bj][n] + gt[bj][n] * acc[ai][bj][m][n];
+                        const unsigned eo = ro + (unsigned)(bj * 128 + n * 16);
+                        if (OUT_F32) GST4(xout, eo * 4u, v);
+                        else { u32x2 w; w.x = pk2(v[0], v[1]); w.y = pk2(v[2], v[3]); GST2(xout, eo * 2u, w); }
                         if (!LAST) {
                             const f32x4 q = v * v; s += (q[0] + q[1]) + (q[2] + q[3]);
-                            const f32x4 o = v * gm[bj][n]; u32x2 w; w.x = pk2(o[0], o[1]); w.y = pk2(o[2], o[3]); *(u32x2*)(xg + off + bj * 128 + n * 16) = w;
+                            const f32x4 o = v * gm[bj][n]; u32x2 w; w.x = pk2(o[0], o[1]); w.y = pk2(o[2], o[3]); GST2(xg, eo * 2u, w);
                         }
                     }
-                if (!LAST) { s += __shfl_xor(s, 16); s += __shfl_xor(s, 32); if (fq == 0) unsafeAtomicAdd(ssq + row, s); }
-            }
+                if (!LAST) { s += sx(s, 16, lane_e); s += sx(s, 32, lane_e); if (fq == 0) unsafeAtomicAdd(ssq + (row0 + ai * 128 + m * 16), s); }
+            }
+        }
     }
 };
 
@@ -267,23 +307,36 @@
 }
 struct EpiGU {
     const float* ssq; const float* shw; const float* cw; const float* cbias; bf16_t* act; float* halo; float* fixp; float* fixu;
-    __device__ __forceinline__ void operator()(const f32x4 (&acc)[2][2][4][2], const Unit& u, int wr, int wc, int fr, int fq) const {
+    __device__ __forceinline__ void operator()(const f32x4 (&acc)[2][2][4][2], const Unit& u, int wr, int wc, int fr_in, int fq_in) const {
+        int fr = fr_in, fq = fq_in; asm volatile("" : "+v"(fr), "+v"(fq));
         const int b = u.pm >> 3;
         const int fcol = u.pn * 128 + wc * 32 + 4 * fq;
-        const float* bias = shw + (size_t)b * 5632 + u.pn * 256 + wc * 32 + 4 * fq;
+        const float* bias = shw + (size_t)b * 5632 + u.pn * 256;
+        const unsigned boff = (unsigned)(wc * 32 + 4 * fq) * 4u;
+        const int row0 = u.pm * 256 + wr * 64 + fr;
+        float rsv[2][4];
+#pragma unroll
+        for (int ai = 0; ai < 2; ++ai)
+#pragma unroll
+            for (int m = 0; m < 4; ++m) rsv[ai][m] = GLD1(ssq, (unsigned)row0 * 4u + (ai * 128 + m * 16) * 4);
+#pragma unroll
+        for (int ai = 0; ai < 2; ++ai)
+#pragma unroll
+            for (int m = 0; m < 4; ++m) rsv[ai][m] = rsqrtf(rsv[ai][m] * (1.0f / 1024.0f) + EPS);
+        const unsigned aoff0 = ((unsigned)row0 * (unsigned)FF + (unsigned)fcol) * 2u;
 #pragma unroll
         for (int n = 0; n < 2; ++n) {
-            const f32x4 bg = *(const f32x4*)(bias + n * 16), bu = *(const f32x4*)(bias + 128 + n * 16);
-            const f32x4 w0 = *(const f32x4*)(cw + fcol + n * 16), w1 = *(const f32x4*)(cw + FF + fcol + n * 16), w2 = *(const f32x4*)(cw + 2 * FF + fcol + n * 16);
-            const f32x4 cb = *(const f32x4*)(cbias + fcol + n * 16);
+            const f32x4 bg = GLD4(bias, boff + n * 64), bu = GLD4(bias, boff + 512 + n * 64);
+            const unsigned co = (unsigned)fcol * 4u + n * 64;
+            const f32x4 w0 = GLD4(cw, co), w1 = GLD4(cw, co + FF * 4), w2 = GLD4(cw, co + 2 * FF * 4);
+            const f32x4 cb = GLD4(cbias, co);
 #pragma unroll
             for (int ai = 0; ai < 2; ++ai) {
                 const int gs = u.pm * 4 + ai * 2 + wr;
                 f32x4 p1 = (f32x4){0.f, 0.f, 0.f, 0.f}, p2 = p1;
 #pragma unroll
                 for (int m = 0; m < 4; ++m) {
-                    const int row = gs * 64 + m * 16 + fr;
-                    const float rs = rsqrtf(ssq[row] * (1.0f / 1024.0f) + EPS);
+                    const float rs = rsv[ai][m];
                     const f32x4 g = acc[ai][0][m][n] * rs + bg;
                     const f32x4 up = acc[ai][1][m][n] * rs + bu;
                     const f32x4 c1 = ror4<1>(g), c2 = ror4<2>(g);
@@ -291,15 +344,15 @@
                     const f32x4 g2 = fr >= 2 ? c2 : p2;
                     if (m == 0 && fr < 2) {
                         f32x4 pp = w2 * g + cb; if (fr == 1) pp = pp + w1 * g1;
-                        const size_t fo = ((size_t)gs * 2 + fr) * FF + fcol + n * 16;
-                        *(f32x4*)(fixp + fo) = pp; *(f32x4*)(fixu + fo) = up;
+                        const unsigned fo = ((unsigned)(gs * 2 + fr) * (unsigned)FF + (unsigned)fcol) * 4u + n * 64;
+                        GST4(fixp, fo, pp); GST4(fixu, fo, up);
                     } else {
                         const f32x4 a = w2 * g + w1 * g1 + w0 * g2 + cb;
                         const f32x4 o = silu4(a) * up;
                         u32x2 w; w.x = pk2(o[0], o[1]); w.y = pk2(o[2], o[3]);
-                        *(u32x2*)(act + (size_t)row * FF + fcol + n * 16) = w;
+                        GST2(act, aoff0 + (unsigned)((ai * 128 + m * 16) * FF) * 2u + n * 32, w);
                     }
-                    if (m == 3 && fr >= 14) *(f32x4*)(halo + ((size_t)gs * 2 + (fr - 14)) * FF + fcol + n * 16) = g;
+                    if (m == 3 && fr >= 14) GST4(halo, ((unsigned)(gs * 2 + (fr - 14)) * (unsigned)FF + (unsigned)fcol) * 4u + n * 64, g);
                     p1 = c1; p2 = c2;
                 }
             }
@@ -368,7 +421,7 @@
                     }
                     float G[4], Gp[4];
 #pragma unroll
-                    for (int g = 0; g < 4; ++g) { G[g] = (sp[4 * g] + sp[4 * g + 1]) + (sp[4 * g + 2] + sp[4 * g + 3]); Gp[g] = __shfl_xor(G[g], 32); }
+                    for (int g = 0; g < 4; ++g) { G[g] = (sp[4 * g] + sp[4 * g + 1]) + (sp[4 * g + 2] + sp[4 * g + 3]); Gp[g] = sx(G[g], 32, lane); }
                     float suf = carry; float w[16];
 #pragma unroll
                     for (int g = 3; g >= 0; --g) {
@@ -456,7 +509,7 @@
                 if (!valid) z[i] = -3.0e38f;
                 bm = fmaxf(bm, z[i]);
             }
-            bm = fmaxf(bm, __shfl_xor(bm, 32));
+            bm = fmaxf(bm, sx(bm, 32, lane));
             const float mnew = fmaxf(mrun, bm);
             const float alpha = __builtin_amdgcn_exp2f(mrun - mnew);
             mrun = mnew;
@@ -475,7 +528,7 @@
             }
         }
     }
-    lsum += __shfl_xor(lsum, 32);
+    lsum += sx(lsum, 32, lane);
     const float inv = 1.0f / lsum;
     bf16_t* yp = Y + (rowbase + qw0 + r) * 1024 + head * 64 + 4 * hh;
 #pragma unroll
@@ -566,7 +619,7 @@
             for (int g = 0; g < 4; ++g) {
                 Ag[g] = (av_[4 * g] * av_[4 * g + 1]) * (av_[4 * g + 2] * av_[4 * g + 3]);
                 Bg[g] = ((uv_[4 * g] * av_[4 * g + 1] + uv_[4 * g + 1]) * av_[4 * g + 2] + uv_[4 * g + 2]) * av_[4 * g + 3] + uv_[4 * g + 3];
-                pA[g] = __shfl_xor(Ag[g], 32); pB[g] = __shfl_xor(Bg[g], 32);
+                pA[g] = sx(Ag[g], 32, lane); pB[g] = sx(Bg[g], 32, lane);
             }
             float hcur = hstate, start[4];
 #pragma unroll
@@ -603,9 +656,9 @@
     }
 }
 
-__device__ __forceinline__ float wave_sum(float v) {
-#pragma unroll
-    for (int o = 1; o < 64; o <<= 1) v += __shfl_xor(v, o);
+__device__ __forceinline__ float wave_sum(float v, int lane) {
+#pragma unroll
+    for (int o = 1; o < 64; o <<= 1) v += sx(v, o, lane);
     return v;
 }
 __device__ __forceinline__ int headperm(int n) { return (n & ~255) | (((n >> 5) & 1) << 7) | (((n >> 6) & 3) << 5) | (n & 31); }
@@ -687,8 +740,8 @@
     extern __shared__ __attribute__((aligned(16))) unsigned char lds_raw[];
     LAS unsigned char* lds = (LAS unsigned char*)lds_raw;
     cg::grid_group grid = cg::this_grid();
-#define GSYNC_CG() do { grid.sync(); } while (0)
-#define GSYNC() do { int l_; asm volatile("v_mbcnt_lo_u32_b32 %0, -1, 0\n\tv_mbcnt_hi_u32_b32 %0, -1, %0" : "=v"(l_)); xcd_barrier(xbar, wid_s == 0 && l_ == 0); } while (0)
+#define GSYNC_CG() do { if (args.ws == nullptr) grid.sync(); GSYNC(); } while (0)
+#define GSYNC() do { int l_; asm volatile("v_mbcnt_lo_u32_b32 %0, -1, 0\n\tv_mbcnt_hi_u32_b32 %0, -1, %0" : "=v"(l_)); xcd_barrier(xbar, wid_s == 0 && l_ == 0); if (DUP_MASK & 4) xcd_barrier(xbar, wid_s == 0 && l_ == 0); } while (0)
     const int G = gridDim.x, bid = blockIdx.x, NGW = G * 8;
     const int wid_s = __builtin_amdgcn_readfirstlane((int)threadIdx.x >> 6);
     XcdBarrier xbar;
@@ -705,11 +758,12 @@
     const float* norm_mix_g = args.in[4]; const float* norm_ffn_g = args.in[5];
     float* MOD = (float*)(ws + WS_MOD); float* SHW = (float*)(ws + WS_SHW);
     float* SSQ0 = (float*)(ws + WS_SSQ0); float* SSQ1 = (float*)(ws + WS_SSQ1); float* SSQ2 = (float*)(ws + WS_SSQ2); float* SSQ3 = (float*)(ws + WS_SSQ3);
-    bf16_t* XG = (bf16_t*)(ws + WS_XG); bf16_t* PB = (bf16_t*)(ws + WS_P); bf16_t* YB = (bf16_t*)(ws + WS_Y); bf16_t* ACT = (bf16_t*)(ws + WS_ACT);
+    bf16_t* XG = (bf16_t*)(ws + WS_XG); bf16_t* PB = (bf16_t*)(ws + WS_P); bf16_t* YB = (bf16_t*)(ws + WS_Y); bf16_t* ACT = (bf16_t*)(ws + WS_ACT); bf16_t* XS = (bf16_t*)(ws + WS_XS);
     float* HALO = (float*)(ws + WS_HALO); float* FIXP = (float*)(ws + WS_FIXP); float* FIXU = (float*)(ws + WS_FIXU);
     bf16_t* W_IN0 = (bf16_t*)(ws + WS_W_IN0); bf16_t* W_OUT0 = (bf16_t*)(ws + WS_W_OUT0); bf16_t* W_GU0 = (bf16_t*)(ws + WS_W_GU0); bf16_t* W_DN0 = (bf16_t*)(ws + WS_W_DN0);
     bf16_t* W_IN1 = (bf16_t*)(ws + WS_W_IN1); bf16_t* W_OUT1 = (bf16_t*)(ws + WS_W_OUT1); bf16_t* W_GU1 = (bf16_t*)(ws + WS_W_GU1); bf16_t* W_DN1 = (bf16_t*)(ws + WS_W_DN1);
 
+    for (int prep = 0; prep < ((DUP_MASK & 8) ? 2 : 1); ++prep) {
     for (int item = bid; item < 256; item += G) {
         PHASE_IDS
         const int l = item >> 7, chunk = item & 127;
@@ -797,7 +851,7 @@
                 const f32x4 q = v[rr][j] * v[rr][j]; sacc += (q[0] + q[1]) + (q[2] + q[3]);
                 const f32x4 o = v[rr][j] * gm[rr][j]; u32x2 w; w.x = pk2(o[0], o[1]); w.y = pk2(o[2], o[3]); op[64 * j] = w;
             }
-            sacc = wave_sum(sacc);
+            sacc = wave_sum(sacc, lane);
             if (lane == 0) SSQ0[m] = sacc;
         }
     }
@@ -828,13 +882,13 @@
             const bool h5 = (lane & 32) != 0, h4 = (lane & 16) != 0, h3 = (lane & 8) != 0, h2 = (lane & 4) != 0;
             float e8[8], e4[4], e2[2];
 #pragma unroll
-            for (int j = 0; j < 8; ++j) { const float snd = h5 ? d[j] : d[j + 8], kp = h5 ? d[j + 8] : d[j]; e8[j] = kp + __shfl_xor(snd, 32); }
-#pragma unroll
-            for (int j = 0; j < 4; ++j) { const float snd = h4 ? e8[j] : e8[j + 4], kp = h4 ? e8[j + 4] : e8[j]; e4[j] = kp + __shfl_xor(snd, 16); }
-#pragma unroll
-            for (int j = 0; j < 2; ++j) { const float snd = h3 ? e4[j] : e4[j + 2], kp = h3 ? e4[j + 2] : e4[j]; e2[j] = kp + __shfl_xor(snd, 8); }
-            float tot; { const float snd = h2 ? e2[0] : e2[1], kp = h2 ? e2[1] : e2[0]; tot = kp + __shfl_xor(snd, 4); }
-            tot += __shfl_xor(tot, 2); tot += __shfl_xor(tot, 1);
+            for (int j = 0; j < 8; ++j) { const float snd = h5 ? d[j] : d[j + 8], kp = h5 ? d[j + 8] : d[j]; e8[j] = kp + sx(snd, 32, lane); }
+#pragma unroll
+            for (int j = 0; j < 4; ++j) { const float snd = h4 ? e8[j] : e8[j + 4], kp = h4 ? e8[j + 4] : e8[j]; e4[j] = kp + sx(snd, 16, lane); }
+#pragma unroll
+            for (int j = 0; j < 2; ++j) { const float snd = h3 ? e4[j] : e4[j + 2], kp = h3 ? e4[j + 2] : e4[j]; e2[j] = kp + sx(snd, 8, lane); }
+            float tot; { const float snd = h2 ? e2[0] : e2[1], kp = h2 ? e2[1] : e2[0]; tot = kp + sx(snd, 4, lane); }
+            tot += sx(tot, 2, lane); tot += sx(tot, 1, lane);
             const int bsel = (h5 ? 8 : 0) + (h4 ? 4 : 0) + (h3 ? 2 : 0) + (h2 ? 1 : 0);
             if ((lane & 3) == 0) outp[(size_t)bsel * N + p] = tot;
         }
@@ -842,6 +896,7 @@
     }
     GSYNC();
 
+    }
     pg8::StaticOrder S;
     {
         PHASE_IDS
@@ -849,6 +904,14 @@
         EpiIn<0> E{SSQ0, SHW + SHW_IN0, 2560, PB, args.in[14], args.in[15]};
         pg8::gemm_phase<EpiIn<0>>(lds, g, S, E, tid);
     }
+#if (DUP_MASK & 32)
+    {
+        PHASE_IDS
+        pg8::Gemm g{XG, W_IN0, M, 2560, 1024}; S.init(M, 2560, G, bid);
+        EpiIn<0> E{SSQ0, SHW + SHW_IN0, 2560, PB, args.in[14], args.in[15]};
+        pg8::gemm_phase<EpiIn<0>>(lds, g, S, E, tid);
+    }
+#endif
     GSYNC();
 
     {
@@ -856,6 +919,7 @@
         PHASE_IDS
         LruArgs LA{XR, GR, YB, args.in[7], args.in[8], args.in[9], args.in[10], args.in[11], args.in[12], args.in[13]};
         for (int rep = 0; rep < ((DUP_MASK & 1) ? 2 : 1); ++rep) {
+        for (int rep2 = 0; rep2 < ((DUP_MASK & 256) ? 2 : 1); ++rep2)
         for (int item = bid; item < 256; item += G) lru_item(lds, LA, item, tid, wid, lane);
         for (int u = bid; u < 1024; u += G) {
             const int rr = u >> 8, i = u & 255, hi = i >> 7, bh = i & 127;
@@ -870,8 +934,8 @@
     {
         PHASE_IDS
         pg8::Gemm g{YB, W_OUT0, M, 1024, 1024}; S.init(M, 1024, G, bid);
-        EpiRes<false> E{x, args.out, MOD + 2 * 1024, norm_ffn_g, MOD + 4 * 1024, XG, SSQ1};
-        pg8::gemm_phase<EpiRes<false>>(lds, g, S, E, tid);
+        EpiRes<true, false, false> E{x, XS, MOD + 2 * 1024, norm_ffn_g, MOD + 4 * 1024, XG, SSQ1};
+        pg8::gemm_phase<EpiRes<true, false, false>>(lds, g, S, E, tid);
     }
     GSYNC();
 
@@ -887,27 +951,37 @@
             {
                 const bf16_t* Qb = PB; const bf16_t* Kb = PB + (size_t)M * 1024; const bf16_t* Vb = Kb + (size_t)M * 256;
                 PHASE_IDS
+                for (int rep = 0; rep < ((DUP_MASK & 16) ? 2 : 1); ++rep)
                 for (int u = bid; u < 2048; u += G) { const int qc = u & 31, kvh = (u >> 5) & 3, bb = u >> 7; swa_unit(lds, Qb, Kb, Vb, args.in[20], YB, bb, kvh, qc, tid, wid, lane); }
             }
             GSYNC();
             {
                 PHASE_IDS
                 pg8::Gemm g{YB, W_OUT1, M, 1024, 1024}; S.init(M, 1024, G, bid);
-                EpiRes<false> E{args.out, args.out, MOD + (size_t)16 * 6144 + 2 * 1024, norm_ffn_g + 1024, MOD + (size_t)16 * 6144 + 4 * 1024, XG, SSQ3};
-                pg8::gemm_phase<EpiRes<false>>(lds, g, S, E, tid);
+                EpiRes<false, false, false> E{XS, XS, MOD + (size_t)16 * 6144 + 2 * 1024, norm_ffn_g + 1024, MOD + (size_t)16 * 6144 + 4 * 1024, XG, SSQ3};
+                pg8::gemm_phase<EpiRes<false, false, false>>(lds, g, S, E, tid);
             }
             GSYNC();
         }
+#if (DUP_MASK & 64)
         {
             PHASE_IDS
             pg8::Gemm g{XG, layer ? W_GU1 : W_GU0, M, 5632, 1024}; S.init(M, 5632, G, bid);
             EpiGU E{layer ? SSQ3 : SSQ1, SHW + (layer ? SHW_GU1 : SHW_GU0), args.in[24] + (size_t)layer * 3 * FF, args.in[25] + (size_t)layer * FF, ACT, HALO, FIXP, FIXU};
-            for (int rep = 0; rep < ((DUP_MASK & 2) ? 2 : 1); ++rep) pg8::gemm_phase<EpiGU>(lds, g, S, E, tid);
+            pg8::gemm_phase<EpiGU>(lds, g, S, E, tid);
+        }
+#endif
+        {
+            PHASE_IDS
+            pg8::Gemm g{XG, layer ? W_GU1 : W_GU0, M, 5632, 1024}; S.init(M, 5632, G, bid);
+            EpiGU E{layer ? SSQ3 : SSQ1, SHW + (layer ? SHW_GU1 : SHW_GU0), args.in[24] + (size_t)layer * 3 * FF, args.in[25] + (size_t)layer * FF, ACT, HALO, FIXP, FIXU};
+            pg8::gemm_phase<EpiGU>(lds, g, S, E, tid);
         }
         GSYNC();
         {
             PHASE_IDS
             const float* cw = args.in[24] + (size_t)layer * 3 * FF;
+            for (int rep = 0; rep < ((DUP_MASK & 128) ? 2 : 1); ++rep)
             for (int idx = bid * 512 + tid; idx < 512 * 2 * 704; idx += G * 512) {
                 const int c4 = idx % 704, sr = idx / 704, s = sr & 1, gs = sr >> 1;
                 const size_t fo = ((size_t)gs * 2 + s) * FF + 4 * c4;
@@ -926,14 +1000,14 @@
         if (layer == 0) {
             PHASE_IDS
             pg8::Gemm g{ACT, W_DN0, M, 1024, FF}; S.init(M, 1024, G, bid);
-            EpiRes<false> E{args.out, args.out, MOD + 5 * 1024, norm_mix_g + 1024, MOD + (size_t)16 * 6144 + 1 * 1024, XG, SSQ2};
-            pg8::gemm_phase<EpiRes<false>>(lds, g, S, E, tid);
+            EpiRes<false, false, false> E{XS, XS, MOD + 5 * 1024, norm_mix_g + 1024, MOD + (size_t)16 * 6144 + 1 * 1024, XG, SSQ2};
+            pg8::gemm_phase<EpiRes<false, false, false>>(lds, g, S, E, tid);
             GSYNC();
         } else {
             PHASE_IDS
             pg8::Gemm g{ACT, W_DN1, M, 1024, FF}; S.init(M, 1024, G, bid);
-            EpiRes<true> E{args.out, args.out, MOD + (size_t)16 * 6144 + 5 * 1024, nullptr, nullptr, nullptr, nullptr};
-            pg8::gemm_phase<EpiRes<true>>(lds, g, S, E, tid);
+            EpiRes<false, true, true> E{XS, args.out, MOD + (size_t)16 * 6144 + 5 * 1024, nullptr, nullptr, nullptr, nullptr};
+            pg8::gemm_phase<EpiRes<false, true, true>>(lds, g, S, E, tid);
         }
     }
 }
```

After: 2.104 ms. 4.0% less time.
